# Kernel optimization log

Hardware: AMD Instinct MI355X
Metric: run time of the kernel (lower is better)

The kernel has to match this reference:

```python
"""One inference step of a 1-layer hybrid decoder trunk (Hymba-style parallel head groups).

Each layer has two pre-RMSNorm sub-layers, both modulated adaLN-style (shift, scale, gate) by a
per-sequence conditioning vector c.
  1. Token mixing with two parallel head groups that read the same normalised input.
     One combined input projection is split as [glu_a | glu_b | q | k | v | gate].
       A: Conformer convolution on 512 channels: GLU, causal depthwise conv (width 31),
          LayerNorm over channels, swish.
       B: RetNet retention with 8 heads (dk = dv = 64), rotary positions, multi-scale decay
          gamma_h = 1 - 2^(-5-h), chunkwise-recurrent form, per-head GroupNorm, swish gate.
     The two group outputs are concatenated (512 + 512) and passed through ONE output projection.
  2. Dense squared-ReLU MLP (hidden width 4*D_MODEL).
A final RMSNorm is applied after the trunk.

Inputs
  x_prompt   (BATCH, SEQ, D_MODEL)            positions 0..SEQ-1
  x_sample   (DEC_BATCH, DEC_SEQ, D_MODEL)    positions PAST_LEN..PAST_LEN+DEC_SEQ-1
  cache_conv (DEPTH, DEC_BATCH, CONV_K-1, CONV_CH)      last 30 GLU outputs (conv input rows)
  state_ret  (DEPTH, DEC_BATCH, RET_HEADS, RET_DK, RET_DV)  retention state after PAST_LEN tokens
  c_prompt   (BATCH, D_MODEL)
  c_sample   (DEC_BATCH, D_MODEL)
  followed by the weights, stacked over DEPTH, and g_final.

Returns (y_prompt, y_sample, conv_prompt, ret_prompt, conv_sample, ret_sample)
  y_prompt    (BATCH, SEQ, D_MODEL)
  y_sample    (DEC_BATCH, DEC_SEQ, D_MODEL)
  conv_prompt (DEPTH, BATCH, CONV_K-1, CONV_CH)
  ret_prompt  (DEPTH, BATCH, RET_HEADS, RET_DK, RET_DV)
  conv_sample (DEPTH, DEC_BATCH, CONV_K-1, CONV_CH)
  ret_sample  (DEPTH, DEC_BATCH, RET_HEADS, RET_DK, RET_DV)
"""
import jax, jax.numpy as jnp
from jax import lax

D_MODEL = 1024
BATCH = 8
SEQ = 2048
DEPTH = 1
DEC_BATCH = 128
DEC_SEQ = 4
PAST_LEN = 16384

CONV_CH = D_MODEL // 2
CONV_K = 31
RET_HEADS = 8
RET_W = D_MODEL - CONV_CH
RET_DK = RET_W // RET_HEADS
RET_DV = RET_W // RET_HEADS
D_IN = 2 * CONV_CH + 4 * RET_W
D_FF = 4 * D_MODEL
RET_CHUNK = 128
ROPE_THETA = 10000.0
EPS = 1e-6
N_MOD = 6


def rmsnorm(x, g):
    xf = x.astype(jnp.float32)
    y = xf * lax.rsqrt(jnp.mean(xf * xf, axis=-1, keepdims=True) + EPS)
    return (y * g.astype(jnp.float32)).astype(x.dtype)


def layernorm(x, g, b):
    xf = x.astype(jnp.float32)
    mu = jnp.mean(xf, axis=-1, keepdims=True)
    var = jnp.mean(jnp.square(xf - mu), axis=-1, keepdims=True)
    y = (xf - mu) * lax.rsqrt(var + EPS) * g.astype(jnp.float32) + b.astype(jnp.float32)
    return y.astype(x.dtype)


def rotary(x, pos):
    half = x.shape[-1] // 2
    inv = ROPE_THETA ** (-jnp.arange(half, dtype=jnp.float32) / half)
    ang = pos.astype(jnp.float32)[:, None] * inv[None, :]
    cos = jnp.cos(ang)[None, :, None, :]
    sin = jnp.sin(ang)[None, :, None, :]
    xf = x.astype(jnp.float32)
    x1, x2 = xf[..., :half], xf[..., half:]
    return jnp.concatenate([x1 * cos - x2 * sin, x1 * sin + x2 * cos], axis=-1).astype(x.dtype)


def retention_log_decay():
    return jnp.log1p(-jnp.exp2(-5.0 - jnp.arange(RET_HEADS, dtype=jnp.float32)))


def retention_chunk(S, qkv):
    q, k, v = qkv
    C = q.shape[2]
    log_g = retention_log_decay()
    idx = jnp.arange(C, dtype=jnp.float32)
    diff = idx[:, None] - idx[None, :]
    decay = jnp.where(diff >= 0, jnp.exp(log_g[:, None, None] * jnp.maximum(diff, 0.0)), 0.0)
    scores = jnp.einsum('bhid,bhjd->bhij', q, k) * decay[None]
    o_intra = jnp.einsum('bhij,bhjv->bhiv', scores, v)
    q_dec = q * jnp.exp(log_g[:, None] * (idx[None, :] + 1.0))[None, :, :, None]
    o_cross = jnp.einsum('bhid,bhdv->bhiv', q_dec, S)
    k_dec = k * jnp.exp(log_g[:, None] * (C - 1.0 - idx[None, :]))[None, :, :, None]
    S_new = jnp.exp(log_g * C)[None, :, None, None] * S + jnp.einsum('bhjd,bhjv->bhdv', k_dec, v)
    return S_new, o_intra + o_cross


def retention_scan(q, k, v, S0):
    B, L, H, _ = q.shape
    C = RET_CHUNK if L % RET_CHUNK == 0 else L
    n = L // C

    def to_chunks(t):
        return t.astype(jnp.float32).reshape(B, n, C, H, t.shape[-1]).transpose(1, 0, 3, 2, 4)

    S_fin, o = lax.scan(retention_chunk, S0.astype(jnp.float32), (to_chunks(q), to_chunks(k), to_chunks(v)))
    o = o.transpose(1, 0, 3, 2, 4).reshape(B, L, H, RET_DV)
    return o, S_fin


def decoder_layer(x, c, conv_hist, ret_state, pos0, w_ada, b_ada, g_mix, w_in, conv_w, conv_b,
                  conv_ln_g, conv_ln_b, ret_ln_g, ret_ln_b, w_out, g_ffn, w_ff1, w_ff2):
    B, L, _ = x.shape
    mod = jax.nn.silu(c) @ w_ada + b_ada
    sh1, sc1, gt1, sh2, sc2, gt2 = [m[:, None, :] for m in jnp.split(mod, N_MOD, axis=-1)]

    h = rmsnorm(x, g_mix) * (1 + sc1) + sh1
    proj = h @ w_in
    cuts = [CONV_CH, 2 * CONV_CH, 2 * CONV_CH + RET_W, 2 * CONV_CH + 2 * RET_W, 2 * CONV_CH + 3 * RET_W]
    a, b, q, k, v, g = jnp.split(proj, cuts, axis=-1)

    u = a * jax.nn.sigmoid(b)
    u_ext = jnp.concatenate([conv_hist.astype(u.dtype), u], axis=1)
    dw = lax.conv_general_dilated(u_ext, conv_w[:, None, :].astype(u.dtype), window_strides=(1,),
                                  padding='VALID', dimension_numbers=('NWC', 'WIO', 'NWC'),
                                  feature_group_count=CONV_CH) + conv_b
    conv_out = jax.nn.silu(layernorm(dw, conv_ln_g, conv_ln_b))
    new_hist = u_ext[:, L:]

    pos = pos0 + jnp.arange(L)
    q = rotary(q.reshape(B, L, RET_HEADS, RET_DK), pos) * (RET_DK ** -0.5)
    k = rotary(k.reshape(B, L, RET_HEADS, RET_DK), pos)
    v = v.reshape(B, L, RET_HEADS, RET_DV)
    o, new_state = retention_scan(q, k, v, ret_state)
    o = layernorm(o, ret_ln_g.reshape(RET_HEADS, RET_DV), ret_ln_b.reshape(RET_HEADS, RET_DV))
    ret_out = o.astype(x.dtype).reshape(B, L, RET_W) * jax.nn.silu(g)

    mix = jnp.concatenate([conv_out, ret_out], axis=-1) @ w_out
    x = x + gt1 * mix

    h2 = rmsnorm(x, g_ffn) * (1 + sc2) + sh2
    ff = jnp.square(jax.nn.relu(h2 @ w_ff1)) @ w_ff2
    x = x + gt2 * ff
    return x, new_hist, new_state.astype(ret_state.dtype)


def setup_inputs(seed: int = 0) -> dict:
    key = jax.random.key(seed)
    ks = jax.random.split(key, 24)
    f32 = jnp.float32

    def nrm(k, shape, scale):
        return jax.random.normal(k, shape, f32) * scale

    return {
        'x_prompt': nrm(ks[0], (BATCH, SEQ, D_MODEL), 1.0),
        'x_sample': nrm(ks[1], (DEC_BATCH, DEC_SEQ, D_MODEL), 1.0),
        'cache_conv': nrm(ks[2], (DEPTH, DEC_BATCH, CONV_K - 1, CONV_CH), 0.5),
        'state_ret': nrm(ks[3], (DEPTH, DEC_BATCH, RET_HEADS, RET_DK, RET_DV), 1.0),
        'c_prompt': nrm(ks[4], (BATCH, D_MODEL), 1.0),
        'c_sample': nrm(ks[5], (DEC_BATCH, D_MODEL), 1.0),
        'w_ada': nrm(ks[6], (DEPTH, D_MODEL, N_MOD * D_MODEL), 0.5 * D_MODEL ** -0.5),
        'b_ada': nrm(ks[7], (DEPTH, N_MOD * D_MODEL), 0.02),
        'g_mix': 1.0 + nrm(ks[8], (DEPTH, D_MODEL), 0.02),
        'w_in': nrm(ks[9], (DEPTH, D_MODEL, D_IN), D_MODEL ** -0.5),
        'conv_w': nrm(ks[10], (DEPTH, CONV_K, CONV_CH), CONV_K ** -0.5),
        'conv_b': nrm(ks[11], (DEPTH, CONV_CH), 0.02),
        'conv_ln_g': 1.0 + nrm(ks[12], (DEPTH, CONV_CH), 0.02),
        'conv_ln_b': nrm(ks[13], (DEPTH, CONV_CH), 0.02),
        'ret_ln_g': 1.0 + nrm(ks[14], (DEPTH, RET_W), 0.02),
        'ret_ln_b': nrm(ks[15], (DEPTH, RET_W), 0.02),
        'w_out': nrm(ks[16], (DEPTH, D_MODEL, D_MODEL), D_MODEL ** -0.5),
        'g_ffn': 1.0 + nrm(ks[17], (DEPTH, D_MODEL), 0.02),
        'w_ff1': nrm(ks[18], (DEPTH, D_MODEL, D_FF), D_MODEL ** -0.5),
        'w_ff2': nrm(ks[19], (DEPTH, D_FF, D_MODEL), D_FF ** -0.5),
        'g_final': 1.0 + nrm(ks[20], (D_MODEL,), 0.02),
    }


def reference(x_prompt, x_sample, cache_conv, state_ret, c_prompt, c_sample, w_ada, b_ada, g_mix,
              w_in, conv_w, conv_b, conv_ln_g, conv_ln_b, ret_ln_g, ret_ln_b, w_out, g_ffn,
              w_ff1, w_ff2, g_final):
    hp, hs = x_prompt, x_sample
    bp = x_prompt.shape[0]
    conv_p, ret_p, conv_s, ret_s = [], [], [], []
    for l in range(DEPTH):
        params = (w_ada[l], b_ada[l], g_mix[l], w_in[l], conv_w[l], conv_b[l], conv_ln_g[l],
                  conv_ln_b[l], ret_ln_g[l], ret_ln_b[l], w_out[l], g_ffn[l], w_ff1[l], w_ff2[l])
        zero_hist = jnp.zeros((bp, CONV_K - 1, CONV_CH), x_prompt.dtype)
        zero_state = jnp.zeros((bp, RET_HEADS, RET_DK, RET_DV), state_ret.dtype)
        hp, cp, rp = decoder_layer(hp, c_prompt, zero_hist, zero_state, 0, *params)
        hs, cs, rs = decoder_layer(hs, c_sample, cache_conv[l], state_ret[l], PAST_LEN, *params)
        conv_p.append(cp)
        ret_p.append(rp)
        conv_s.append(cs)
        ret_s.append(rs)
    y_prompt = rmsnorm(hp, g_final)
    y_sample = rmsnorm(hs, g_final)
    return (y_prompt, y_sample, jnp.stack(conv_p), jnp.stack(ret_p), jnp.stack(conv_s), jnp.stack(ret_s))
```

## Files before the change

kernel.hip:

```cpp
#include <hip/hip_runtime.h>
#include <hip/hip_cooperative_groups.h>
#include <cstdio>
#include <cstdint>
namespace pg8 {
#define PG8_LAS __attribute__((address_space(3)))
typedef unsigned short bf16_t;
typedef short bf16x8 __attribute__((ext_vector_type(8)));
typedef float f32x4 __attribute__((ext_vector_type(4)));
typedef unsigned u32x4 __attribute__((ext_vector_type(4)));
constexpr int BM = 256, BK = 64, HALF = 128, HTB = HALF * BK * 2  , STAGE_BYTES = 8 * HTB, NXCD = 8, WGM = 8;

__host__ __device__ __forceinline__ int lds_byte(int r, int c) { const int st = (r >> 4) * 2 + (c >> 5), rr = r & 15, cc = c & 31, ob = rr * 64 + cc * 2; return st * 1024 + (ob ^ (((ob >> 9) & 1) << 5)); }
__host__ __device__ __forceinline__ void stage_rc(int b, int& R, int& C) { const int st = b / 1024, sb = b % 1024, swz = sb ^ (((sb >> 9) & 1) << 5); R = (st >> 1) * 16 + swz / 64; C = (st & 1) * 32 + (swz % 64) / 2; }
__host__ __device__ __forceinline__ int perm32(int rho) { const int n = rho >> 4, i = rho & 15; return 8 * (i >> 2) + 4 * n + (i & 3); }

struct Unit { int pm, pn; };
struct Gemm { const bf16_t* A; const bf16_t* Bt; int M, N, K; };

struct StaticOrder {
    int nM, nN, nwg, G, c;
    __host__ __device__ void init(int M, int N, int G_, int c_) { nM = M / BM; nN = N / BM; nwg = nM * nN; G = G_; c = c_; }
    __host__ __device__ bool next(int i, Unit& u) const {
        const long L = (long)i * G + c; if (L >= nwg) return false;
        int wgid = (int)L; { const int q = nwg / NXCD, r = nwg % NXCD, xcd = wgid % NXCD, off = wgid / NXCD; wgid = (xcd < r ? xcd * (q + 1) : r * (q + 1) + (xcd - r) * q) + off; }
        const int nig = WGM * nN, gid = wgid / nig, fm = gid * WGM, gsz = (nM - fm) < WGM ? (nM - fm) : WGM;
        u.pm = fm + ((wgid % nig) % gsz); u.pn = (wgid % nig) / gsz; return true;
    }
    __device__ __forceinline__ void a_ready(const Unit&) const {}
    __device__ __forceinline__ void done(const Unit&) const {}
};

__device__ __forceinline__ unsigned cvt_pk_bf16(float lo, float hi) { unsigned r; asm volatile("v_cvt_pk_bf16_f32 %0, %1, %2" : "=v"(r) : "v"(lo), "v"(hi)); return r; }
typedef float f32x2 __attribute__((ext_vector_type(2)));
__device__ __forceinline__ float sigmoid_f(float x) { return __builtin_amdgcn_rcpf(1.0f + __expf(-x)); }
__device__ __forceinline__ int bidx_of_row(int r) { return r < 16384 ? (r >> 11) : 8 + ((r - 16384) >> 2); }
__device__ __forceinline__ int posidx_of_row(int r) { return r < 16384 ? (r & 2047) : 2048 + ((r - 16384) & 3); }

struct EpiIn {
    static constexpr bool PERM = true, AFTER_DRAIN = false;
    bf16_t *U, *Q, *Kb, *V, *G; const float* cosT; const float* sinT;
    __device__ __forceinline__ void operator()(const f32x4 (&acc)[2][2][4][2], const Unit& u, int wr, int wc, int fr, int fq) const {
        const int row0 = u.pm * BM + wr * 64 + fr; const int o0 = wc * 32 + 8 * fq; const int pn = u.pn;
        if (pn < 4) {
#pragma unroll
            for (int ai = 0; ai < 2; ++ai)
#pragma unroll
                for (int m = 0; m < 4; ++m) { const int r = row0 + ai * HALF + m * 16;
                    const f32x4 a0 = acc[ai][0][m][0], a1 = acc[ai][0][m][1], b0 = acc[ai][1][m][0], b1 = acc[ai][1][m][1];
                    u32x4 w; w.x = cvt_pk_bf16(a0[0] * sigmoid_f(b0[0]), a0[1] * sigmoid_f(b0[1])); w.y = cvt_pk_bf16(a0[2] * sigmoid_f(b0[2]), a0[3] * sigmoid_f(b0[3]));
                    w.z = cvt_pk_bf16(a1[0] * sigmoid_f(b1[0]), a1[1] * sigmoid_f(b1[1])); w.w = cvt_pk_bf16(a1[2] * sigmoid_f(b1[2]), a1[3] * sigmoid_f(b1[3]));
                    *(u32x4*)(U + (size_t)r * 512 + 128 * pn + o0) = w; }
        } else if (pn < 8) {
            const bool isq = pn < 6; bf16_t* base = isq ? Q : Kb; const float sc = isq ? 0.125f : 1.0f;
            const int colb = (4 * ((pn - 4) & 1) + wc) * 64 + 8 * fq;
#pragma unroll
            for (int ai = 0; ai < 2; ++ai)
#pragma unroll
                for (int m = 0; m < 4; ++m) { const int r = row0 + ai * HALF + m * 16; const int pi = posidx_of_row(r);
                    const f32x4 c0 = *(const f32x4*)(cosT + pi * 32 + 8 * fq), c1 = *(const f32x4*)(cosT + pi * 32 + 8 * fq + 4);
                    const f32x4 s0 = *(const f32x4*)(sinT + pi * 32 + 8 * fq), s1 = *(const f32x4*)(sinT + pi * 32 + 8 * fq + 4);
                    const f32x4 x10 = acc[ai][0][m][0], x11 = acc[ai][0][m][1], x20 = acc[ai][1][m][0], x21 = acc[ai][1][m][1];
                    const f32x4 p0 = (x10 * c0 - x20 * s0) * sc, p1 = (x11 * c1 - x21 * s1) * sc, q0 = (x10 * s0 + x20 * c0) * sc, q1 = (x11 * s1 + x21 * c1) * sc;
                    u32x4 w; w.x = cvt_pk_bf16(p0[0], p0[1]); w.y = cvt_pk_bf16(p0[2], p0[3]); w.z = cvt_pk_bf16(p1[0], p1[1]); w.w = cvt_pk_bf16(p1[2], p1[3]);
                    *(u32x4*)(base + (size_t)r * 512 + colb) = w;
                    w.x = cvt_pk_bf16(q0[0], q0[1]); w.y = cvt_pk_bf16(q0[2], q0[3]); w.z = cvt_pk_bf16(q1[0], q1[1]); w.w = cvt_pk_bf16(q1[2], q1[3]);
                    *(u32x4*)(base + (size_t)r * 512 + colb + 32) = w; }
        } else {
            const bool isg = pn >= 10; bf16_t* base = isg ? G : V; const int colb = 256 * ((pn - 8) & 1) + o0;
#pragma unroll
            for (int ai = 0; ai < 2; ++ai)
#pragma unroll
                for (int m = 0; m < 4; ++m) { const int r = row0 + ai * HALF + m * 16;
#pragma unroll
                    for (int bj = 0; bj < 2; ++bj) { f32x4 v0 = acc[ai][bj][m][0], v1 = acc[ai][bj][m][1];
                        if (isg) {
#pragma unroll
                            for (int e = 0; e < 4; ++e) { v0[e] = v0[e] * sigmoid_f(v0[e]); v1[e] = v1[e] * sigmoid_f(v1[e]); } }
                        u32x4 w; w.x = cvt_pk_bf16(v0[0], v0[1]); w.y = cvt_pk_bf16(v0[2], v0[3]); w.z = cvt_pk_bf16(v1[0], v1[1]); w.w = cvt_pk_bf16(v1[2], v1[3]);
                        *(u32x4*)(base + (size_t)r * 512 + colb + bj * HALF) = w; } }
        }
    }
};

struct EpiRes {
    static constexpr bool PERM = false, AFTER_DRAIN = false;
    const float* xp; const float* xs; float* out; const float* gate;
    __device__ __forceinline__ void operator()(const f32x4 (&acc)[2][2][4][2], const Unit& u, int wr, int wc, int fr, int fq) const {
        const int col0 = u.pn * BM + wc * 32 + 4 * fq;
#pragma unroll
        for (int ai = 0; ai < 2; ++ai)
#pragma unroll
            for (int m = 0; m < 4; ++m) { const int r = u.pm * BM + ai * HALF + wr * 64 + m * 16 + fr;
                const float* xr = r < 16384 ? xp + (size_t)r * 1024 : xs + (size_t)(r - 16384) * 1024; const float* gr = gate + (size_t)bidx_of_row(r) * 6144;
#pragma unroll
                for (int bj = 0; bj < 2; ++bj)
#pragma unroll
                    for (int n = 0; n < 2; ++n) { const int c = col0 + bj * HALF + n * 16;
                        const f32x4 xv = *(const f32x4*)(xr + c), gv = *(const f32x4*)(gr + c);
                        *(f32x4*)(out + (size_t)r * 1024 + c) = xv + gv * acc[ai][bj][m][n]; } }
    }
};

struct EpiFF1 {
    static constexpr bool PERM = true, AFTER_DRAIN = false;
    bf16_t* H;
    __device__ __forceinline__ void operator()(const f32x4 (&acc)[2][2][4][2], const Unit& u, int wr, int wc, int fr, int fq) const {
        const int row0 = u.pm * BM + wr * 64 + fr; const int col0 = u.pn * BM + wc * 32 + 8 * fq;
#pragma unroll
        for (int ai = 0; ai < 2; ++ai)
#pragma unroll
            for (int m = 0; m < 4; ++m) { bf16_t* rowp = H + (size_t)(row0 + ai * HALF + m * 16) * 4096 + col0;
#pragma unroll
                for (int bj = 0; bj < 2; ++bj) { f32x4 v0 = acc[ai][bj][m][0], v1 = acc[ai][bj][m][1];
#pragma unroll
                    for (int e = 0; e < 4; ++e) { const float a = fmaxf(v0[e], 0.f), b = fmaxf(v1[e], 0.f); v0[e] = a * a; v1[e] = b * b; }
                    u32x4 w; w.x = cvt_pk_bf16(v0[0], v0[1]); w.y = cvt_pk_bf16(v0[2], v0[3]); w.z = cvt_pk_bf16(v1[0], v1[1]); w.w = cvt_pk_bf16(v1[2], v1[3]);
                    *(u32x4*)(rowp + bj * HALF) = w; } }
    }
};

template <class Epi, class Sched, bool ALIGN_EPI = false, bool SP2 = false>
__device__ __forceinline__ void gemm_phase(PG8_LAS unsigned char* lds, const Gemm g, const Sched& S, const Epi& E) {
    const int tid = threadIdx.x, wid = __builtin_amdgcn_readfirstlane(tid >> 6), lane = tid & 63, wr = wid >> 2, wc = wid & 3, fr = lane & 15, fq = lane >> 4;
    const int K = g.K, nt = K / BK;
    unsigned voffA[2], voffB[2];
#pragma unroll
    for (int i = 0; i < 2; ++i) { int R, C; stage_rc(tid * 16 + i * 8192, R, C); const int Rb = Epi::PERM ? ((R & ~31) + perm32(R & 31)) : R;
        voffA[i] = (unsigned)(R * K + C) * 2u; voffB[i] = (unsigned)(Rb * K + C) * 2u; }
    const size_t kstep = (size_t)(BK * 2);
    const size_t hstep = (size_t)HALF * K * 2;
    const size_t tstep = 2 * hstep;
    const unsigned ldsw = (unsigned)wid * 1024u;
    const int aoff = lds_byte(wr * 64 + fr, fq * 8), boff = lds_byte(wc * 32 + fr, fq * 8);
#define PG8_SA(b, h) (((b) * 2 + (h)) * HTB)
#define PG8_SB(b, h) ((4 + (b) * 2 + (h)) * HTB)
#define PG8_STAGE(bufoff, gbase, voff) do { _Pragma("unroll") for (int _i = 0; _i < 2; ++_i) \
        __builtin_amdgcn_global_load_lds((const unsigned*)((const char*)(gbase) + (voff)[_i]), (PG8_LAS unsigned*)(lds + (bufoff) + ldsw + _i * 8192), 16, 0, 0); } while (0)
#define PG8_LDA(dst, b, h) do { _Pragma("unroll") for (int m = 0; m < 4; ++m) _Pragma("unroll") for (int k = 0; k < 2; ++k) dst[m][k] = *(const PG8_LAS bf16x8*)(lds + PG8_SA(b, h) + aoff + m * 2048 + k * 1024); } while (0)
#define PG8_LDB(dst, b, h) do { _Pragma("unroll") for (int n = 0; n < 2; ++n) _Pragma("unroll") for (int k = 0; k < 2; ++k) dst[n][k] = *(const PG8_LAS bf16x8*)(lds + PG8_SB(b, h) + boff + n * 2048 + k * 1024); } while (0)
#define PG8_MMA(ai, bj, At, Bt) do { __builtin_amdgcn_s_setprio(1); _Pragma("unroll") for (int m = 0; m < 4; ++m) _Pragma("unroll") for (int n = 0; n < 2; ++n) _Pragma("unroll") for (int k = 0; k < 2; ++k) \
        acc[ai][bj][m][n] = __builtin_amdgcn_mfma_f32_16x16x32_bf16(Bt[n][k], At[m][k], acc[ai][bj][m][n], 0, 0, 0); __builtin_amdgcn_s_setprio(0); } while (0)
#define PG8_WAIT_V(n) asm volatile("s_waitcnt vmcnt(" #n ")" ::: "memory")
#define PG8_WAIT_L(n) asm volatile("s_waitcnt lgkmcnt(" #n ")" ::: "memory")
#define PG8_BAR __builtin_amdgcn_s_barrier()
#define PG8_SCHED __builtin_amdgcn_sched_barrier(0)
    Unit cur, nxt; int ui = 0;
    if (!S.next(0, cur)) return;
    f32x4 acc[2][2][4][2];
#pragma unroll
    for (int a = 0; a < 2; ++a)
#pragma unroll
        for (int b = 0; b < 2; ++b)
#pragma unroll
            for (int m = 0; m < 4; ++m)
#pragma unroll
                for (int n = 0; n < 2; ++n) acc[a][b][m][n] = (f32x4){0.f, 0.f, 0.f, 0.f};
    bf16x8 At[4][2], B0[2][2], B1[2][2];
    const char* cA = (const char*)g.A + (size_t)cur.pm * tstep; const char* cB = (const char*)g.Bt + (size_t)cur.pn * tstep;
    S.a_ready(cur);
    if constexpr (SP2) {
        PG8_STAGE(PG8_SB(0, 0), cB, voffB); PG8_STAGE(PG8_SB(0, 1), cB + hstep, voffB); PG8_STAGE(PG8_SA(0, 0), cA, voffA); PG8_STAGE(PG8_SA(0, 1), cA + hstep, voffA);
        if (wr == 1) PG8_BAR;
        PG8_WAIT_V(2); PG8_BAR;
        PG8_STAGE(PG8_SB(1, 0), cB + kstep, voffB); PG8_STAGE(PG8_SA(1, 0), cA + kstep, voffA); PG8_STAGE(PG8_SB(1, 1), cB + hstep + kstep, voffB);
        PG8_WAIT_V(6); PG8_BAR;
    } else {
        PG8_STAGE(PG8_SB(0, 0), cB, voffB); PG8_STAGE(PG8_SA(0, 0), cA, voffA); PG8_STAGE(PG8_SB(0, 1), cB + hstep, voffB); PG8_STAGE(PG8_SA(0, 1), cA + hstep, voffA);
        if (wr == 1) PG8_BAR;
        PG8_WAIT_V(4); PG8_BAR;
        PG8_STAGE(PG8_SB(1, 0), cB + kstep, voffB); PG8_STAGE(PG8_SA(1, 0), cA + kstep, voffA); PG8_STAGE(PG8_SB(1, 1), cB + hstep + kstep, voffB);
        PG8_WAIT_V(6); PG8_BAR;
    }
    for (;;) {
        const bool has_next = S.next(ui + 1, nxt);
        const char* nA = has_next ? (const char*)g.A + (size_t)nxt.pm * tstep : cA; const char* nB = has_next ? (const char*)g.Bt + (size_t)nxt.pn * tstep : cB;
        for (int t = 0; t < nt; t += 2) {
            const bool last = (t == nt - 2);
            const char* a1 = cA + (size_t)(t + 1) * kstep;
            const char* a2 = last ? nA : cA + (size_t)(t + 2) * kstep; const char* b2 = last ? nB : cB + (size_t)(t + 2) * kstep;
            const char* a3 = a2 + kstep; const char* b3 = b2 + kstep;
            if (last && has_next) S.a_ready(nxt);
            if constexpr (SP2) {
            PG8_LDB(B0, 0, 0); PG8_LDB(B1, 0, 1); PG8_SCHED; PG8_LDA(At, 0, 0); PG8_STAGE(PG8_SA(1, 1), a1 + hstep, voffA);
            PG8_WAIT_V(8); PG8_WAIT_L(0); PG8_BAR; PG8_MMA(0, 0, At, B0); PG8_MMA(0, 1, At, B1); PG8_BAR; PG8_SCHED;
            PG8_LDA(At, 0, 1); PG8_STAGE(PG8_SB(0, 0), b2, voffB); PG8_STAGE(PG8_SB(0, 1), b2 + hstep, voffB); PG8_STAGE(PG8_SA(0, 0), a2, voffA);
            PG8_WAIT_V(8); PG8_WAIT_L(0); PG8_BAR; PG8_MMA(1, 0, At, B0); PG8_MMA(1, 1, At, B1); PG8_BAR; PG8_SCHED;
            PG8_LDB(B0, 1, 0); PG8_LDB(B1, 1, 1); PG8_SCHED; PG8_LDA(At, 1, 0); PG8_STAGE(PG8_SA(0, 1), a2 + hstep, voffA);
            PG8_WAIT_V(8); PG8_WAIT_L(0); PG8_BAR; PG8_MMA(0, 0, At, B0); PG8_MMA(0, 1, At, B1); PG8_BAR; PG8_SCHED;
            PG8_LDA(At, 1, 1); PG8_STAGE(PG8_SB(1, 0), b3, voffB); PG8_STAGE(PG8_SB(1, 1), b3 + hstep, voffB); PG8_STAGE(PG8_SA(1, 0), a3, voffA);
            PG8_WAIT_V(8); PG8_WAIT_L(0); PG8_BAR; PG8_MMA(1, 0, At, B0); PG8_MMA(1, 1, At, B1); PG8_BAR; PG8_SCHED;
            } else {
            PG8_LDB(B0, 0, 0); PG8_SCHED; PG8_LDA(At, 0, 0); PG8_STAGE(PG8_SA(1, 1), a1 + hstep, voffA);
            PG8_WAIT_L(8); PG8_BAR; PG8_WAIT_L(0); PG8_MMA(0, 0, At, B0); PG8_BAR; PG8_SCHED;
            PG8_LDB(B1, 0, 1); PG8_STAGE(PG8_SB(0, 0), b2, voffB);
            PG8_BAR; PG8_WAIT_L(0); PG8_MMA(0, 1, At, B1); PG8_BAR;
            PG8_LDA(At, 0, 1); PG8_STAGE(PG8_SA(0, 0), a2, voffA);
            PG8_BAR; PG8_WAIT_L(0); PG8_MMA(1, 0, At, B0); PG8_BAR; PG8_SCHED;
            PG8_STAGE(PG8_SB(0, 1), b2 + hstep, voffB);
            PG8_WAIT_V(6); PG8_BAR; PG8_MMA(1, 1, At, B1); PG8_BAR;
            PG8_LDB(B0, 1, 0); PG8_SCHED; PG8_LDA(At, 1, 0); PG8_STAGE(PG8_SA(0, 1), a2 + hstep, voffA);
            PG8_WAIT_L(8); PG8_BAR; PG8_WAIT_L(0); PG8_MMA(0, 0, At, B0); PG8_BAR; PG8_SCHED;
            PG8_LDB(B1, 1, 1); PG8_STAGE(PG8_SB(1, 0), b3, voffB);
            PG8_BAR; PG8_WAIT_L(0); PG8_MMA(0, 1, At, B1); PG8_BAR;
            PG8_LDA(At, 1, 1); PG8_STAGE(PG8_SA(1, 0), a3, voffA);
            PG8_BAR; PG8_WAIT_L(0); PG8_MMA(1, 0, At, B0); PG8_BAR; PG8_SCHED;
            PG8_STAGE(PG8_SB(1, 1), b3 + hstep, voffB);
            PG8_WAIT_V(6); PG8_BAR; PG8_MMA(1, 1, At, B1); PG8_BAR;
            }
        }
        if constexpr (ALIGN_EPI) { if (wr == 0) PG8_BAR; }
        if constexpr (!Epi::AFTER_DRAIN) { E(acc, cur, wr, wc, fr, fq); S.done(cur); }
        if (!has_next) break;
#pragma unroll
        for (int a = 0; a < 2; ++a)
#pragma unroll
            for (int b = 0; b < 2; ++b)
#pragma unroll
                for (int m = 0; m < 4; ++m)
#pragma unroll
                    for (int n = 0; n < 2; ++n) acc[a][b][m][n] = (f32x4){0.f, 0.f, 0.f, 0.f};
        cur = nxt; cA = nA; cB = nB; ++ui;
        if constexpr (ALIGN_EPI) { if (wr == 1) PG8_BAR; }
    }
    PG8_WAIT_V(0);
    if constexpr (!ALIGN_EPI) { if (wr == 0) PG8_BAR; }
    PG8_BAR;
    if constexpr (Epi::AFTER_DRAIN) { E.fused(acc, cur, wr, wc, fr, fq, lds, wid, lane); S.done(cur); }
#undef PG8_SA
#undef PG8_SB
#undef PG8_STAGE
#undef PG8_LDA
#undef PG8_LDB
#undef PG8_MMA
#undef PG8_WAIT_V
#undef PG8_WAIT_L
#undef PG8_BAR
#undef PG8_SCHED
}
}
namespace cg = cooperative_groups;
#define LAS __attribute__((address_space(3)))
#define DI __device__ __forceinline__
typedef unsigned short bf16;
typedef float f32x4 __attribute__((ext_vector_type(4)));
typedef float f32x16 __attribute__((ext_vector_type(16)));
typedef short bf16x8 __attribute__((ext_vector_type(8)));
typedef unsigned u32x4 __attribute__((ext_vector_type(4)));
typedef unsigned u32x2 __attribute__((ext_vector_type(2)));

#ifndef MK_ONE_LAUNCH
#define MK_ONE_LAUNCH 1
#endif
constexpr int NPHASE = 10;
constexpr int D = 1024, MP = 16384, MS = 512, M = MP + MS, DIN = 3072, FF = 4096, NB = 136, NMOD = 6144;
constexpr float EPS = 1e-6f;
constexpr size_t MiB = 1u << 20;
constexpr size_t SZ512 = (size_t)M * 512 * 2;
constexpr size_t WS_WIN = 1 * MiB, WS_WOUT = 7 * MiB, WS_W1 = 9 * MiB, WS_W2 = 17 * MiB, WS_MOD = 25 * MiB, WS_COS = 29 * MiB, WS_SIN = 29 * MiB + 512 * 1024, WS_XN = 30 * MiB;
constexpr size_t WS_U = 63 * MiB, WS_Q = WS_U + SZ512, WS_K = WS_Q + SZ512, WS_V = WS_K + SZ512, WS_G = WS_V + SZ512, WS_MIX = WS_G + SZ512, WS_L = WS_MIX + (size_t)M * 1024 * 2, WS_H = 63 * MiB;
constexpr size_t WS_END = WS_L + 16 * MiB;
static_assert(WS_XN + (size_t)M * D * 2 <= WS_U && WS_H + (size_t)M * FF * 2 <= 256 * MiB && WS_END <= 256 * MiB, "d_ws map");
constexpr size_t OUT_Y = 0, OUT_CONVP = (size_t)M * D, OUT_RETP = OUT_CONVP + 8 * 30 * 512, OUT_CONVS = OUT_RETP + 8 * 8 * 4096, OUT_RETS = OUT_CONVS + 128 * 30 * 512, OUT_END = OUT_RETS + (size_t)128 * 8 * 4096;
constexpr int LDS_BYTES = 147456;

__device__ const double INV_FREQ[32] = {1.0, 0.7498942093324559, 0.5623413251903491, 0.4216965034285822, 0.31622776601683794, 0.23713737056616552, 0.1778279410038923, 0.1333521432163324, 0.1, 0.07498942093324558, 0.05623413251903491, 0.042169650342858224, 0.03162277660168379, 0.023713737056616554, 0.01778279410038923, 0.01333521432163324, 0.01, 0.007498942093324558, 0.005623413251903491, 0.004216965034285823, 0.0031622776601683794, 0.0023713737056616554, 0.0017782794100389228, 0.001333521432163324, 0.001, 0.0007498942093324559, 0.0005623413251903491, 0.00042169650342858224, 0.00031622776601683794, 0.00023713737056616554, 0.00017782794100389227, 0.0001333521432163324};
__device__ const float LOG2G[8] = {-0.04580368961312479f, -0.02272007650008353f, -0.011315313227834146f, -0.005646563141142063f, -0.0028205190623786626f, -0.0014095702546713536f, -0.0007046129765893727f, -0.0003522634716290214f};

#define LDS_WAIT() asm volatile("s_waitcnt lgkmcnt(0)" ::: "memory")
DI unsigned f2bf(float f) { unsigned u = __builtin_bit_cast(unsigned, f); return (u + 0x7fffu + ((u >> 16) & 1u)) >> 16; }
DI unsigned pk2(float lo, float hi) { return f2bf(lo) | (f2bf(hi) << 16); }
DI float bf2f(unsigned h) { return __builtin_bit_cast(float, h << 16); }
DI float bflo(unsigned w) { return __builtin_bit_cast(float, w << 16); }
DI float bfhi(unsigned w) { return __builtin_bit_cast(float, w & 0xffff0000u); }
DI float sigm(float x) { return __builtin_amdgcn_rcpf(1.0f + __expf(-x)); }
DI float ex2(float x) { return __builtin_amdgcn_exp2f(x); }
DI float wave_sum(float v) {
#pragma unroll
    for (int o = 1; o < 64; o <<= 1) v += __shfl_xor(v, o);
    return v;
}
DI float sum16(float v) { v += __shfl_xor(v, 1); v += __shfl_xor(v, 2); v += __shfl_xor(v, 4); v += __shfl_xor(v, 8); return v; }

struct Args { const float* in[21]; float* out; unsigned char* ws; int ph_lo, ph_hi; };
struct Ctx {
    LAS unsigned char* lds; int tid, lane, wave, G, bid;
    const float *xp, *xs, *cache, *state, *cp, *cs, *w_ada, *b_ada, *g_mix, *w_in, *conv_w, *conv_b, *cln_g, *cln_b, *rln_g, *rln_b, *w_out, *g_ffn, *w_ff1, *w_ff2, *g_fin;
    float* out; bf16 *Wt_in, *Wt_out, *Wt_1, *Wt_2, *XN, *U, *Q, *K, *V, *Gt, *MIX, *H; float *MOD, *cosT, *sinT, *L;
};

DI f32x4 tile16(const LAS bf16* A, int lda, const LAS bf16* Bt, int ldb, int m0, int n0, int K, int lane) {
    const int r = lane & 15, q = lane >> 4; f32x4 acc = {0.f, 0.f, 0.f, 0.f};
    const LAS bf16* ap = A + (m0 + r) * lda + q * 8; const LAS bf16* bp = Bt + (n0 + r) * ldb + q * 8;
    for (int k = 0; k < K; k += 32) { const bf16x8 a = *(const LAS bf16x8*)(ap + k); const bf16x8 b = *(const LAS bf16x8*)(bp + k); acc = __builtin_amdgcn_mfma_f32_16x16x32_bf16(a, b, acc, 0, 0, 0); }
    return acc;
}

DI int win_dest_row(int c0) {
    if (c0 < 512) return 256 * (c0 >> 7) + (c0 & 127);
    if (c0 < 1024) { const int c = c0 - 512; return 256 * (c >> 7) + 128 + (c & 127); }
    if (c0 < 2048) { const int grp = (c0 - 1024) >> 9, c = (c0 - 1024) & 511, head = c >> 6, half = (c >> 5) & 1; return 256 * (4 + 2 * grp + (head >> 2)) + 128 * half + 32 * (head & 3); }
    return c0;
}
DI void p0_transpose_item(const float* W, int K, int N, bf16* WT, bool win, LAS float* scr, int item, int lane) {
    const int nblk = N / 32, kb = item / nblk, nb = item % nblk, k0 = 64 * kb, n0 = 32 * nb;
    const int drow = win ? win_dest_row(n0) : n0;
#pragma unroll 8
    for (int i = 0; i < 32; ++i) { const int kk = 2 * i + (lane >> 5); scr[kk * 33 + (lane & 31)] = W[(size_t)(k0 + kk) * N + n0 + (lane & 31)]; }
    LDS_WAIT();
    const int c = lane & 7;
#pragma unroll
    for (int j = 0; j < 4; ++j) { const int n = (lane >> 3) + 8 * j; const LAS float* s = scr + (8 * c) * 33 + n;
        u32x4 o; o.x = pk2(s[0 * 33], s[1 * 33]); o.y = pk2(s[2 * 33], s[3 * 33]); o.z = pk2(s[4 * 33], s[5 * 33]); o.w = pk2(s[6 * 33], s[7 * 33]);
        *(u32x4*)(WT + (size_t)(drow + n) * K + k0 + 8 * c) = o; }
    LDS_WAIT();
}
DI void p0_mod(const Ctx& F) {
    for (int cb = F.bid; cb < 192; cb += F.G) {
    const int n0 = 32 * cb; LAS float* OUT = (LAS float*)F.lds;
    const int r32 = F.lane & 31, hi = F.lane >> 5, k0 = F.wave * 128 + 8 * hi;
    f32x16 acc[5];
#pragma unroll
    for (int mt = 0; mt < 5; ++mt)
#pragma unroll
        for (int i = 0; i < 16; ++i) acc[mt][i] = 0.f;
    const float* crow[5];
#pragma unroll
    for (int mt = 0; mt < 5; ++mt) { const int r = mt * 32 + r32; crow[mt] = (r < 8 ? F.cp + (size_t)r * D : F.cs + (size_t)((r < NB ? r : 8) - 8) * D) + k0; }
    const bool v4 = (128 + r32) < NB;
#pragma unroll 1
    for (int kh = 0; kh < 2; ++kh) {
        float bw[4][8];
#pragma unroll
        for (int ks = 0; ks < 4; ++ks)
#pragma unroll
            for (int j = 0; j < 8; ++j) bw[ks][j] = F.w_ada[(size_t)(k0 + (kh * 4 + ks) * 16 + j) * NMOD + n0 + r32];
#pragma unroll
        for (int ks = 0; ks < 4; ++ks) {
            bf16x8 b;
#pragma unroll
            for (int j = 0; j < 8; ++j) b[j] = (short)f2bf(bw[ks][j]);
            f32x4 x0[5], x1[5];
#pragma unroll
            for (int mt = 0; mt < 5; ++mt) { x0[mt] = *(const f32x4*)(crow[mt] + (kh * 4 + ks) * 16); x1[mt] = *(const f32x4*)(crow[mt] + (kh * 4 + ks) * 16 + 4); }
#pragma unroll
            for (int mt = 0; mt < 5; ++mt) { bf16x8 a;
#pragma unroll
                for (int j = 0; j < 4; ++j) { a[j] = (short)f2bf(x0[mt][j] * sigm(x0[mt][j])); a[4 + j] = (short)f2bf(x1[mt][j] * sigm(x1[mt][j])); }
                if (mt == 4 && !v4) a = (bf16x8){0, 0, 0, 0, 0, 0, 0, 0};
                acc[mt] = __builtin_amdgcn_mfma_f32_32x32x16_bf16(a, b, acc[mt], 0, 0, 0); }
        }
    }
    for (int w = 0; w < 8; ++w) {
        if (F.wave == w) {
#pragma unroll
            for (int mt = 0; mt < 5; ++mt)
#pragma unroll
                for (int i = 0; i < 16; ++i) { const int row = mt * 32 + (i & 3) + 8 * (i >> 2) + 4 * hi; const float prev = (w == 0) ? 0.f : OUT[row * 32 + r32]; OUT[row * 32 + r32] = prev + acc[mt][i]; }
        }
        __syncthreads();
    }
    for (int i = F.tid; i < NB * 32; i += 512) { const int r = i >> 5, c = i & 31; F.MOD[(size_t)r * NMOD + n0 + c] = OUT[i] + F.b_ada[n0 + c]; }
    __syncthreads();
    }
}
constexpr int I_IN = (D / 64) * (DIN / 32), I_O = (D / 64) * (D / 32), I_1 = (D / 64) * (FF / 32), I_2 = (FF / 64) * (D / 32), NITEMS = I_IN + I_O + I_1 + I_2;
constexpr int EARLY_ITEMS = 1024;
DI void transpose_items(const Ctx& F, int first, int last, int gw, int ngw) {
    LAS float* scr = (LAS float*)(F.lds + F.wave * 16384);
    for (int it = first + gw; it < last; it += ngw) { int r = it;
        if (r < I_IN) { p0_transpose_item(F.w_in, D, DIN, F.Wt_in, true, scr, r, F.lane); continue; } r -= I_IN;
        if (r < I_O) { p0_transpose_item(F.w_out, D, D, F.Wt_out, false, scr, r, F.lane); continue; } r -= I_O;
        if (r < I_1) { p0_transpose_item(F.w_ff1, D, FF, F.Wt_1, false, scr, r, F.lane); continue; } r -= I_1;
        p0_transpose_item(F.w_ff2, FF, D, F.Wt_2, false, scr, r, F.lane); }
}
DI void p0_prologue(const Ctx& F) {
    if (F.G == 256) { if (F.bid < 192) p0_mod(F); else transpose_items(F, 0, EARLY_ITEMS, (F.bid - 192) * 8 + F.wave, 64 * 8); }
    else { p0_mod(F); transpose_items(F, 0, EARLY_ITEMS, F.bid * 8 + F.wave, F.G * 8); }
}
DI void p1_tables(const Ctx& F) {
    for (int i = F.bid * 512 + F.tid; i < 2052 * 32; i += F.G * 512) { const int p = i >> 5, d = i & 31; const double pos = p < 2048 ? (double)p : (double)(16384 + (p - 2048));
        double rev = pos * INV_FREQ[d] * 0.15915494309189535; rev -= floor(rev); const float fr = (float)rev; F.cosT[i] = __builtin_amdgcn_cosf(fr); F.sinT[i] = __builtin_amdgcn_sinf(fr); }
    transpose_items(F, EARLY_ITEMS, NITEMS, F.bid * 8 + F.wave, F.G * 8);
}

DI void modnorm_phase(const Ctx& F, const float* x0, const float* x1, const float* g, int sh_off, int sc_off) {
    const int gw = F.bid * 8 + F.wave, NGW = F.G * 8;
    for (int m0 = gw * 4; m0 < M; m0 += NGW * 4) {
        f32x4 v[4][4];
#pragma unroll
        for (int rr = 0; rr < 4; ++rr) { const int m = m0 + rr; const float* xrow = m < MP ? x0 + (size_t)m * D : x1 + (size_t)(m - MP) * D; const f32x4* xr = (const f32x4*)xrow + F.lane;
#pragma unroll
            for (int j = 0; j < 4; ++j) v[rr][j] = xr[64 * j]; }
#pragma unroll
        for (int rr = 0; rr < 4; ++rr) { const int m = m0 + rr; const float* mod = F.MOD + (size_t)pg8::bidx_of_row(m) * NMOD; float s = 0.f;
#pragma unroll
            for (int j = 0; j < 4; ++j) s += (v[rr][j].x * v[rr][j].x + v[rr][j].y * v[rr][j].y) + (v[rr][j].z * v[rr][j].z + v[rr][j].w * v[rr][j].w);
            const float rstd = 1.0f / sqrtf(wave_sum(s) * (1.f / D) + EPS);
            u32x2* o8 = (u32x2*)(F.XN + (size_t)m * D) + F.lane;
#pragma unroll
            for (int j = 0; j < 4; ++j) { const f32x4 gv = ((const f32x4*)g)[F.lane + 64 * j], sh = ((const f32x4*)(mod + sh_off))[F.lane + 64 * j], sc = ((const f32x4*)(mod + sc_off))[F.lane + 64 * j];
                const f32x4 y = v[rr][j] * rstd * gv * (sc + 1.0f) + sh; u32x2 w; w.x = pk2(y.x, y.y); w.y = pk2(y.z, y.w); o8[64 * j] = w; } }
    }
}
DI void final_norm_phase(const Ctx& F) {
    const int gw = F.bid * 8 + F.wave, NGW = F.G * 8;
    f32x4 gf[4];
#pragma unroll
    for (int j = 0; j < 4; ++j) gf[j] = ((const f32x4*)F.g_fin)[F.lane + 64 * j];
    for (int m0 = gw * 4; m0 < M; m0 += NGW * 4) {
        f32x4 v[4][4];
#pragma unroll
        for (int rr = 0; rr < 4; ++rr) { f32x4* xr = (f32x4*)(F.out + (size_t)(m0 + rr) * D) + F.lane;
#pragma unroll
            for (int j = 0; j < 4; ++j) v[rr][j] = xr[64 * j]; }
#pragma unroll
        for (int rr = 0; rr < 4; ++rr) { f32x4* xr = (f32x4*)(F.out + (size_t)(m0 + rr) * D) + F.lane; float s = 0.f;
#pragma unroll
            for (int j = 0; j < 4; ++j) s += (v[rr][j].x * v[rr][j].x + v[rr][j].y * v[rr][j].y) + (v[rr][j].z * v[rr][j].z + v[rr][j].w * v[rr][j].w);
            const float rstd = 1.0f / sqrtf(wave_sum(s) * (1.f / D) + EPS);
#pragma unroll
            for (int j = 0; j < 4; ++j) xr[64 * j] = v[rr][j] * rstd * gf[j]; }
    }
}

DI void ret_local_unit(const Ctx& F, int uid) {
    const int b = uid >> 7, h = (uid >> 4) & 7, n = uid & 15, row0 = b * 2048 + n * 128; const float lg = LOG2G[h];
    LAS bf16* KT = (LAS bf16*)F.lds; LAS bf16* VT = (LAS bf16*)(F.lds + 17408);
    { const int j = F.tid >> 2, d0 = (F.tid & 3) * 16; const float f = ex2(lg * (float)(127 - j));
      const u32x4* kp = (const u32x4*)(F.K + (size_t)(row0 + j) * 512 + h * 64 + d0); const u32x4* vp = (const u32x4*)(F.V + (size_t)(row0 + j) * 512 + h * 64 + d0);
      const u32x4 k0 = kp[0], k1 = kp[1], v0 = vp[0], v1 = vp[1];
#pragma unroll
      for (int e = 0; e < 4; ++e) {
          KT[(d0 + 2 * e) * 136 + j] = (bf16)f2bf(bflo(k0[e]) * f); KT[(d0 + 2 * e + 1) * 136 + j] = (bf16)f2bf(bfhi(k0[e]) * f);
          KT[(d0 + 8 + 2 * e) * 136 + j] = (bf16)f2bf(bflo(k1[e]) * f); KT[(d0 + 8 + 2 * e + 1) * 136 + j] = (bf16)f2bf(bfhi(k1[e]) * f);
          VT[(d0 + 2 * e) * 136 + j] = (bf16)(v0[e] & 0xffffu); VT[(d0 + 2 * e + 1) * 136 + j] = (bf16)(v0[e] >> 16);
          VT[(d0 + 8 + 2 * e) * 136 + j] = (bf16)(v1[e] & 0xffffu); VT[(d0 + 8 + 2 * e + 1) * 136 + j] = (bf16)(v1[e] >> 16); } }
    __syncthreads();
    const int r = F.lane & 15, q = F.lane >> 4;
#pragma unroll
    for (int t2 = 0; t2 < 2; ++t2) { const int t = 2 * F.wave + t2, m0 = (t >> 2) * 16, n0 = (t & 3) * 16; const f32x4 acc = tile16(KT, 136, VT, 136, m0, n0, 128, F.lane);
#pragma unroll
        for (int i = 0; i < 4; ++i) F.L[(size_t)uid * 4096 + (m0 + 4 * q + i) * 64 + n0 + r] = acc[i]; }
    __syncthreads();
}
DI void conv_ln_store(const Ctx& F, const LAS float* dwrow, bf16* dst) {
    const f32x4 a = *(const LAS f32x4*)(dwrow + F.lane * 8), b = *(const LAS f32x4*)(dwrow + F.lane * 8 + 4);
    const float mean = wave_sum((a.x + a.y) + (a.z + a.w) + (b.x + b.y) + (b.z + b.w)) * (1.f / 512);
    const f32x4 da = a - mean, db = b - mean;
    const float var = wave_sum((da.x * da.x + da.y * da.y) + (da.z * da.z + da.w * da.w) + (db.x * db.x + db.y * db.y) + (db.z * db.z + db.w * db.w)) * (1.f / 512);
    const float rstd = 1.0f / sqrtf(var + EPS);
    const f32x4 g0 = *(const f32x4*)(F.cln_g + F.lane * 8), g1 = *(const f32x4*)(F.cln_g + F.lane * 8 + 4), b0 = *(const f32x4*)(F.cln_b + F.lane * 8), b1 = *(const f32x4*)(F.cln_b + F.lane * 8 + 4);
    f32x4 y0 = da * rstd * g0 + b0, y1 = db * rstd * g1 + b1;
#pragma unroll
    for (int e = 0; e < 4; ++e) { y0[e] = y0[e] * sigm(y0[e]); y1[e] = y1[e] * sigm(y1[e]); }
    u32x4 w; w.x = pk2(y0[0], y0[1]); w.y = pk2(y0[2], y0[3]); w.z = pk2(y1[0], y1[1]); w.w = pk2(y1[2], y1[3]);
    *(u32x4*)(dst + F.lane * 8) = w;
}
DI void conv_prompt_unit(const Ctx& F, int cid, const float (&w)[31], float bias) {
    const int b = cid >> 6, t0 = (cid & 63) * 32, ch = F.tid;
    LAS bf16* Us = (LAS bf16*)F.lds; LAS float* DW = (LAS float*)(F.lds + 63488);
    for (int c = F.tid; c < 62 * 64; c += 512) { const int row = c >> 6, cc = c & 63, t = t0 - 30 + row; u32x4 v = {0u, 0u, 0u, 0u};
        if (t >= 0) v = *(const u32x4*)(F.U + (size_t)(b * 2048 + t) * 512 + cc * 8);
        *(LAS u32x4*)(Us + row * 512 + cc * 8) = v; }
    __syncthreads();
#pragma unroll 1
    for (int tb = 0; tb < 4; ++tb) { float acc[8];
#pragma unroll
        for (int o = 0; o < 8; ++o) acc[o] = bias;
#pragma unroll
        for (int jj = 0; jj < 38; ++jj) { const float x = bf2f(Us[(tb * 8 + jj) * 512 + ch]);
#pragma unroll
            for (int o = 0; o < 8; ++o) { const int j = jj - o; if (j >= 0 && j < 31) acc[o] += w[j] * x; } }
#pragma unroll
        for (int o = 0; o < 8; ++o) DW[(tb * 8 + o) * 512 + ch] = acc[o]; }
    if (t0 == 2016) {
#pragma unroll 1
        for (int i = 0; i < 30; ++i) F.out[OUT_CONVP + (size_t)(b * 30 + i) * 512 + ch] = bf2f(Us[(32 + i) * 512 + ch]); }
    __syncthreads();
#pragma unroll 1
    for (int i = 0; i < 4; ++i) { const int tt = F.wave + 8 * i; conv_ln_store(F, DW + tt * 512, F.MIX + (size_t)(b * 2048 + t0 + tt) * 1024); }
    __syncthreads();
}
DI void conv_sample_unit(const Ctx& F, int bs, const float (&w)[31], float bias) {
    const int ch = F.tid; LAS float* DW = (LAS float*)F.lds;
    float ext[34];
#pragma unroll
    for (int i = 0; i < 30; ++i) ext[i] = F.cache[(size_t)(bs * 30 + i) * 512 + ch];
#pragma unroll
    for (int t = 0; t < 4; ++t) ext[30 + t] = bf2f(F.U[(size_t)(MP + bs * 4 + t) * 512 + ch]);
#pragma unroll
    for (int t = 0; t < 4; ++t) { float a = bias;
#pragma unroll
        for (int j = 0; j < 31; ++j) a += w[j] * ext[t + j];
        DW[t * 512 + ch] = a; }
#pragma unroll
    for (int i = 0; i < 30; ++i) F.out[OUT_CONVS + (size_t)(bs * 30 + i) * 512 + ch] = ext[4 + i];
    __syncthreads();
    if (F.wave < 4) conv_ln_store(F, DW + F.wave * 512, F.MIX + (size_t)(MP + bs * 4 + F.wave) * 1024);
    __syncthreads();
}
DI void ret_sample_unit(const Ctx& F, int unit) {
    const int bs = unit >> 3, h = unit & 7, rowb = MP + bs * 4, lane = F.lane; const float lg = LOG2G[h];
    LAS float* QT = (LAS float*)(F.lds + F.wave * 2048); LAS float* KT = QT + 256;
    float qv[4], kv[4], vv[4];
#pragma unroll
    for (int i = 0; i < 4; ++i) { const size_t o = (size_t)(rowb + i) * 512 + h * 64 + lane; qv[i] = bf2f(F.Q[o]); kv[i] = bf2f(F.K[o]); vv[i] = bf2f(F.V[o]); QT[lane * 4 + i] = qv[i]; KT[lane * 4 + i] = kv[i]; }
    LDS_WAIT();
    const float g1 = ex2(lg), g2 = ex2(2.f * lg), g3 = ex2(3.f * lg), g4 = ex2(4.f * lg);
    const float gp[4] = {1.0f, g1, g2, g3};
    float A[4][4];
#pragma unroll
    for (int i = 0; i < 4; ++i)
#pragma unroll
        for (int j = 0; j < 4; ++j) A[i][j] = (j <= i) ? wave_sum(qv[i] * kv[j]) * gp[i - j] : 0.f;
    float cross[4] = {0.f, 0.f, 0.f, 0.f};
    const float* S0 = F.state + (size_t)(bs * 8 + h) * 4096 + lane; float* S1 = F.out + OUT_RETS + (size_t)(bs * 8 + h) * 4096 + lane;
    const float kv0 = g3 * vv[0], kv1 = g2 * vv[1], kv2 = g1 * vv[2], kv3 = vv[3];
#pragma unroll 8
    for (int d = 0; d < 64; ++d) { const float s = S0[d * 64]; const f32x4 qd = *(const LAS f32x4*)(QT + d * 4), kd = *(const LAS f32x4*)(KT + d * 4);
        cross[0] += qd[0] * s; cross[1] += qd[1] * s; cross[2] += qd[2] * s; cross[3] += qd[3] * s;
        S1[d * 64] = g4 * s + kd[0] * kv0 + kd[1] * kv1 + kd[2] * kv2 + kd[3] * kv3; }
    const float gq[4] = {g1, g2, g3, g4};
    const float lng = F.rln_g[h * 64 + lane], lnb = F.rln_b[h * 64 + lane];
#pragma unroll
    for (int i = 0; i < 4; ++i) { float o = gq[i] * cross[i];
#pragma unroll
        for (int j = 0; j < 4; ++j) if (j <= i) o += A[i][j] * vv[j];
        const float mean = wave_sum(o) * (1.f / 64), dl = o - mean, var = wave_sum(dl * dl) * (1.f / 64);
        float y = dl * (1.0f / sqrtf(var + EPS)) * lng + lnb; y *= bf2f(F.Gt[(size_t)(rowb + i) * 512 + h * 64 + lane]);
        F.MIX[(size_t)(rowb + i) * 1024 + 512 + h * 64 + lane] = (bf16)f2bf(y); }
    LDS_WAIT();
}
DI void p3a_phase(const Ctx& F) {
    for (int u = F.bid; u < 1024; u += F.G) ret_local_unit(F, u);
    float w[31];
#pragma unroll
    for (int j = 0; j < 31; ++j) w[j] = F.conv_w[j * 512 + F.tid];
    const float bias = F.conv_b[F.tid];
    for (int c = F.bid; c < 512; c += F.G) conv_prompt_unit(F, c, w, bias);
    const int nconv_wg = F.G >= 256 ? 128 : F.G / 2;
    if (F.bid < nconv_wg) { for (int bs = F.bid; bs < 128; bs += nconv_wg) conv_sample_unit(F, bs, w, bias); }
    else { const int nw = (F.G - nconv_wg) * 8; for (int un = (F.bid - nconv_wg) * 8 + F.wave; un < 1024; un += nw) ret_sample_unit(F, un); }
}
DI void ret_out_unit(const Ctx& F, int uid) {
    const int b = uid >> 7, h = (uid >> 4) & 7, n = uid & 15, row0 = b * 2048 + n * 128; const float lg = LOG2G[h];
    LAS bf16* Qs = (LAS bf16*)F.lds; LAS bf16* Ks = (LAS bf16*)(F.lds + 18432); LAS bf16* Vt = (LAS bf16*)(F.lds + 36864); LAS bf16* PA = (LAS bf16*)(F.lds + 62464);
    { const int j = F.tid >> 2, d0 = (F.tid & 3) * 16; const float f = ex2(lg * (float)(j + 1));
      const size_t go = (size_t)(row0 + j) * 512 + h * 64 + d0;
      const u32x4 q0 = ((const u32x4*)(F.Q + go))[0], q1 = ((const u32x4*)(F.Q + go))[1], k0 = ((const u32x4*)(F.K + go))[0], k1 = ((const u32x4*)(F.K + go))[1], v0 = ((const u32x4*)(F.V + go))[0], v1 = ((const u32x4*)(F.V + go))[1];
      *(LAS u32x4*)(Qs + j * 72 + d0) = q0; *(LAS u32x4*)(Qs + j * 72 + d0 + 8) = q1; *(LAS u32x4*)(Ks + j * 72 + d0) = k0; *(LAS u32x4*)(Ks + j * 72 + d0 + 8) = k1;
      u32x4 a0, a1;
#pragma unroll
      for (int e = 0; e < 4; ++e) { a0[e] = pk2(bflo(q0[e]) * f, bfhi(q0[e]) * f); a1[e] = pk2(bflo(q1[e]) * f, bfhi(q1[e]) * f); }
      *(LAS u32x4*)(PA + j * 200 + 128 + d0) = a0; *(LAS u32x4*)(PA + j * 200 + 128 + d0 + 8) = a1;
#pragma unroll
      for (int e = 0; e < 4; ++e) {
          Vt[(d0 + 2 * e) * 200 + j] = (bf16)(v0[e] & 0xffffu); Vt[(d0 + 2 * e + 1) * 200 + j] = (bf16)(v0[e] >> 16);
          Vt[(d0 + 8 + 2 * e) * 200 + j] = (bf16)(v1[e] & 0xffffu); Vt[(d0 + 8 + 2 * e + 1) * 200 + j] = (bf16)(v1[e] >> 16); } }
    { const int e0 = F.tid * 8, d = F.tid >> 3, dv0 = (F.tid & 7) * 8; const float gC = ex2(lg * 128.f);
      f32x4 s0 = {0.f, 0.f, 0.f, 0.f}, s1 = {0.f, 0.f, 0.f, 0.f}; const float* Lb = F.L + (size_t)(uid - n) * 4096 + e0;
      for (int m = 0; m < n; ++m) { const f32x4 l0 = *(const f32x4*)(Lb + (size_t)m * 4096), l1 = *(const f32x4*)(Lb + (size_t)m * 4096 + 4); s0 = s0 * gC + l0; s1 = s1 * gC + l1; }
#pragma unroll
      for (int e = 0; e < 4; ++e) { Vt[(dv0 + e) * 200 + 128 + d] = (bf16)f2bf(s0[e]); Vt[(dv0 + 4 + e) * 200 + 128 + d] = (bf16)f2bf(s1[e]); }
      if (n == 15) { const f32x4 l0 = *(const f32x4*)(Lb + (size_t)15 * 4096), l1 = *(const f32x4*)(Lb + (size_t)15 * 4096 + 4);
          float* rp = F.out + OUT_RETP + (size_t)(b * 8 + h) * 4096 + e0; *(f32x4*)rp = s0 * gC + l0; *(f32x4*)(rp + 4) = s1 * gC + l1; } }
    __syncthreads();
    const int r = F.lane & 15, q = F.lane >> 4, w = F.wave;
    for (int jt = 0; jt < 8; ++jt) {
        if (jt <= w) { const f32x4 acc = tile16(Qs, 72, Ks, 72, 16 * w, 16 * jt, 64, F.lane);
#pragma unroll
            for (int i = 0; i < 4; ++i) { const int ii = 16 * w + 4 * q + i, jj = 16 * jt + r; const float p = (ii >= jj) ? acc[i] * ex2(lg * (float)(ii - jj)) : 0.f; PA[ii * 200 + jj] = (bf16)f2bf(p); } }
        else {
#pragma unroll
            for (int i = 0; i < 4; ++i) PA[(16 * w + 4 * q + i) * 200 + 16 * jt + r] = (bf16)0; }
    }
    __syncthreads();
    f32x4 o[4];
#pragma unroll
    for (int ct = 0; ct < 4; ++ct) o[ct] = tile16(PA, 200, Vt, 200, 16 * w, 16 * ct, 192, F.lane);
    float lng[4], lnb[4];
#pragma unroll
    for (int ct = 0; ct < 4; ++ct) { lng[ct] = F.rln_g[h * 64 + 16 * ct + r]; lnb[ct] = F.rln_b[h * 64 + 16 * ct + r]; }
#pragma unroll
    for (int i = 0; i < 4; ++i) { const int row = row0 + 16 * w + 4 * q + i;
        const float mean = sum16((o[0][i] + o[1][i]) + (o[2][i] + o[3][i])) * (1.f / 64);
        const float d0 = o[0][i] - mean, d1 = o[1][i] - mean, d2 = o[2][i] - mean, d3 = o[3][i] - mean;
        const float rstd = 1.0f / sqrtf(sum16((d0 * d0 + d1 * d1) + (d2 * d2 + d3 * d3)) * (1.f / 64) + EPS);
        const float dd[4] = {d0, d1, d2, d3};
#pragma unroll
        for (int ct = 0; ct < 4; ++ct) { float y = dd[ct] * rstd * lng[ct] + lnb[ct]; y *= bf2f(F.Gt[(size_t)row * 512 + h * 64 + 16 * ct + r]); F.MIX[(size_t)row * 1024 + 512 + h * 64 + 16 * ct + r] = (bf16)f2bf(y); } }
    __syncthreads();
}

template <int NKS>
DI void small_partials(const Ctx& F, const bf16* A, int lda, int arow0, const bf16* Bt, int ldb, int brow0, int brow1) {
    const int r = F.lane & 15, q = F.lane >> 4, kw0 = F.wave * NKS * 32;
    const bf16* ap = A + (size_t)(arow0 + r) * lda + kw0 + 8 * q; const bf16* b0p = Bt + (size_t)(brow0 + r) * ldb + kw0 + 8 * q; const bf16* b1p = Bt + (size_t)(brow1 + r) * ldb + kw0 + 8 * q;
    f32x4 acc[4][2];
#pragma unroll
    for (int rt = 0; rt < 4; ++rt) { acc[rt][0] = (f32x4){0.f, 0.f, 0.f, 0.f}; acc[rt][1] = (f32x4){0.f, 0.f, 0.f, 0.f}; }
#pragma unroll 1
    for (int kb = 0; kb < NKS; kb += 4) {
        bf16x8 a[4][4], b[4][2];
#pragma unroll
        for (int ks = 0; ks < 4; ++ks) {
#pragma unroll
            for (int rt = 0; rt < 4; ++rt) a[ks][rt] = *(const bf16x8*)(ap + (size_t)rt * 16 * lda + (kb + ks) * 32);
            b[ks][0] = *(const bf16x8*)(b0p + (kb + ks) * 32); b[ks][1] = *(const bf16x8*)(b1p + (kb + ks) * 32); }
#pragma unroll
        for (int ks = 0; ks < 4; ++ks)
#pragma unroll
            for (int rt = 0; rt < 4; ++rt) { acc[rt][0] = __builtin_amdgcn_mfma_f32_16x16x32_bf16(a[ks][rt], b[ks][0], acc[rt][0], 0, 0, 0); acc[rt][1] = __builtin_amdgcn_mfma_f32_16x16x32_bf16(a[ks][rt], b[ks][1], acc[rt][1], 0, 0, 0); }
    }
    LAS float* P = (LAS float*)F.lds + F.wave * 64 * 33;
#pragma unroll
    for (int rt = 0; rt < 4; ++rt)
#pragma unroll
        for (int ct = 0; ct < 2; ++ct)
#pragma unroll
            for (int i = 0; i < 4; ++i) P[(16 * rt + 4 * q + i) * 33 + 16 * ct + r] = acc[rt][ct][i];
    __syncthreads();
}
DI float red_sum(const Ctx& F, int row, int col) { const LAS float* P = (const LAS float*)F.lds + row * 33 + col; float s = 0.f;
#pragma unroll
    for (int w = 0; w < 8; ++w) s += P[w * 64 * 33];
    return s; }
DI void small_in_unit(const Ctx& F, int id) {
    const int ru = id & 7, cu = id >> 3, pn = cu >> 3, o = 16 * (cu & 7);
    small_partials<4>(F, F.XN, D, MP + 64 * ru, F.Wt_in, D, 256 * pn + o, 256 * pn + 128 + o);
    const int row = F.tid >> 3, c = (F.tid & 7) * 2, r = MP + 64 * ru + row;
    const float a0 = red_sum(F, row, c), a1 = red_sum(F, row, c + 1), b0 = red_sum(F, row, 16 + c), b1 = red_sum(F, row, 16 + c + 1);
    if (pn < 4) { *(unsigned*)(F.U + (size_t)r * 512 + 128 * pn + o + c) = pk2(a0 * sigm(b0), a1 * sigm(b1)); }
    else if (pn < 8) { const bool isq = pn < 6; bf16* base = isq ? F.Q : F.K; const float sc = isq ? 0.125f : 1.0f; const int d = (o & 31) + c, head = 4 * ((pn - 4) & 1) + (o >> 5), pi = pg8::posidx_of_row(r);
        const float c0 = F.cosT[pi * 32 + d], c1 = F.cosT[pi * 32 + d + 1], s0 = F.sinT[pi * 32 + d], s1 = F.sinT[pi * 32 + d + 1];
        *(unsigned*)(base + (size_t)r * 512 + head * 64 + d) = pk2((a0 * c0 - b0 * s0) * sc, (a1 * c1 - b1 * s1) * sc);
        *(unsigned*)(base + (size_t)r * 512 + head * 64 + 32 + d) = pk2((a0 * s0 + b0 * c0) * sc, (a1 * s1 + b1 * c1) * sc); }
    else { const bool isg = pn >= 10; bf16* base = isg ? F.Gt : F.V; const int col = 256 * ((pn - 8) & 1) + o + c;
        float v0 = a0, v1 = a1, w0 = b0, w1 = b1; if (isg) { v0 *= sigm(v0); v1 *= sigm(v1); w0 *= sigm(w0); w1 *= sigm(w1); }
        *(unsigned*)(base + (size_t)r * 512 + col) = pk2(v0, v1); *(unsigned*)(base + (size_t)r * 512 + col + 128) = pk2(w0, w1); }
    __syncthreads();
}
template <int NKS>
DI void small_res_unit(const Ctx& F, int id, const bf16* A, int lda, const bf16* Bt, const float* xs, const float* gate) {
    const int ru = id & 7, cu = id >> 3;
    small_partials<NKS>(F, A, lda, MP + 64 * ru, Bt, lda, 32 * cu, 32 * cu + 16);
    const int row = F.tid >> 3, c = (F.tid & 7) * 2, rs = 64 * ru + row, r = MP + rs; const float* gr = gate + (size_t)pg8::bidx_of_row(r) * NMOD;
#pragma unroll
    for (int t = 0; t < 2; ++t) { const int col = 32 * cu + 16 * t + c; const float v0 = red_sum(F, row, 16 * t + c), v1 = red_sum(F, row, 16 * t + c + 1);
        const float x0 = xs[(size_t)rs * D + col], x1 = xs[(size_t)rs * D + col + 1];
        F.out[(size_t)r * D + col] = x0 + gr[col] * v0; F.out[(size_t)r * D + col + 1] = x1 + gr[col + 1] * v1; }
    __syncthreads();
}
DI void small_ff1_unit(const Ctx& F, int id) {
    const int ru = id & 7, cu = id >> 3;
    small_partials<4>(F, F.XN, D, MP + 64 * ru, F.Wt_1, D, 32 * cu, 32 * cu + 16);
    const int row = F.tid >> 3, c = (F.tid & 7) * 2, r = MP + 64 * ru + row;
#pragma unroll
    for (int t = 0; t < 2; ++t) { const float v0 = fmaxf(red_sum(F, row, 16 * t + c), 0.f), v1 = fmaxf(red_sum(F, row, 16 * t + c + 1), 0.f);
        *(unsigned*)(F.H + (size_t)r * FF + 32 * cu + 16 * t + c) = pk2(v0 * v0, v1 * v1); }
    __syncthreads();
}

#define XB_TMO      128
#define XB_XCNT(j)  (256  + 64 * (j))
#define XB_XSUB(j)  (1280 + 64 * (j))
#define XB_XGEN(j)  (2304 + 64 * (j))
#define XB_TOP      3328
#define XB_TOPGEN   3392
#define XCD_BAR_WORDS 3456
#define XB_SPIN_CAP (1u << 18)

__device__ __forceinline__ unsigned xb_ld(unsigned* p)              { return __hip_atomic_load(p, __ATOMIC_RELAXED, __HIP_MEMORY_SCOPE_AGENT); }
__device__ __forceinline__ unsigned xb_add(unsigned* p, unsigned v) { return __hip_atomic_fetch_add(p, v, __ATOMIC_RELAXED, __HIP_MEMORY_SCOPE_AGENT); }
__device__ __forceinline__ unsigned xb_xcc_id() { return (unsigned)__builtin_amdgcn_s_getreg((3 << 11) | 20) & 0xFu; }
#define XB_SPIN(cond, bar) do { unsigned _sp = 0; while (cond) { __builtin_amdgcn_s_sleep(1); \
    if ((++_sp & 255u) == 0u) { if (xb_ld(&(bar)[XB_TMO])) break; if (_sp > XB_SPIN_CAP) { atomicAdd(&(bar)[XB_TMO], 1u); break; } } } } while (0)

struct XcdBarrier {
    unsigned* bar; unsigned x;
    volatile LAS unsigned* st;
};

__device__ __forceinline__ XcdBarrier xcd_barrier_post(unsigned* bar, volatile LAS unsigned* st) {
    XcdBarrier b; b.bar = bar; b.x = xb_xcc_id(); b.st = st;
    if (threadIdx.x == 0) (void)xb_add(&bar[XB_XCNT(b.x)], 1u);
    return b;
}
__device__ __forceinline__ void xcd_barrier_complete(unsigned* bar, unsigned x, unsigned& nloc, unsigned& nx) {
    const unsigned G = gridDim.x * gridDim.y * gridDim.z;
    unsigned sum, cnt, mine, sp = 0u;
    for (;;) {
        sum = 0u; cnt = 0u; mine = 0u;
#pragma unroll
        for (unsigned j = 0; j < 16; ++j) { const unsigned c = xb_ld(&bar[XB_XCNT(j)]); sum += c; cnt += (c > 0u) ? 1u : 0u; mine = (j == x) ? c : mine; }
        if (sum == G) break;
        __builtin_amdgcn_s_sleep(1);
        if ((++sp & 255u) == 0u) { if (xb_ld(&bar[XB_TMO])) break; if (sp > XB_SPIN_CAP) { atomicAdd(&bar[XB_TMO], 1u); break; } }
    }
    nloc = mine > 0u ? mine : 1u; nx = cnt > 0u ? cnt : 1u;
}

__device__ __forceinline__ void xcd_barrier(const XcdBarrier& b) {
    asm volatile("s_waitcnt vmcnt(0)" ::: "memory");
    __syncthreads();
    if (threadIdx.x == 0) {
        unsigned* bar = b.bar;
        __builtin_amdgcn_s_waitcnt(0);
        unsigned nloc = b.st[0], nx = b.st[1];
        if (nloc == 0u) { xcd_barrier_complete(bar, b.x, nloc, nx); b.st[0] = nloc; b.st[1] = nx; }
        const unsigned old = xb_add(&bar[XB_XSUB(b.x)], 1u);
        const unsigned gen = old / nloc;
        if (old + 1u == (gen + 1u) * nloc) {
            __builtin_amdgcn_fence(__ATOMIC_RELEASE, "agent");
            asm volatile("s_waitcnt vmcnt(0)" ::: "memory");
            const unsigned og = xb_add(&bar[XB_TOP], 1u);
            const unsigned tg = og / nx;
            if (og + 1u == (tg + 1u) * nx) xb_add(&bar[XB_TOPGEN], 1u);
            else XB_SPIN(xb_ld(&bar[XB_TOPGEN]) == tg, bar);
            __builtin_amdgcn_fence(__ATOMIC_ACQUIRE, "agent");
            xb_add(&bar[XB_XGEN(b.x)], 1u);
            asm volatile("s_waitcnt vmcnt(0)" ::: "memory");
        } else {
            XB_SPIN(xb_ld(&bar[XB_XGEN(b.x)]) == gen, bar);
            __builtin_amdgcn_fence(__ATOMIC_ACQUIRE, "agent");
            asm volatile("s_waitcnt vmcnt(0)" ::: "memory");
        }
    }
    __syncthreads();
}

__global__ void __launch_bounds__(512, 2) fwd_kernel(Args a) {
    extern __shared__ __attribute__((aligned(16))) unsigned char lds_raw[];
    Ctx F;
    F.lds = (LAS unsigned char*)lds_raw; F.tid = threadIdx.x; F.lane = F.tid & 63; F.wave = __builtin_amdgcn_readfirstlane(F.tid >> 6); F.G = gridDim.x; F.bid = blockIdx.x;
    F.xp = a.in[0]; F.xs = a.in[1]; F.cache = a.in[2]; F.state = a.in[3]; F.cp = a.in[4]; F.cs = a.in[5]; F.w_ada = a.in[6]; F.b_ada = a.in[7]; F.g_mix = a.in[8]; F.w_in = a.in[9]; F.conv_w = a.in[10]; F.conv_b = a.in[11];
    F.cln_g = a.in[12]; F.cln_b = a.in[13]; F.rln_g = a.in[14]; F.rln_b = a.in[15]; F.w_out = a.in[16]; F.g_ffn = a.in[17]; F.w_ff1 = a.in[18]; F.w_ff2 = a.in[19]; F.g_fin = a.in[20];
    F.out = a.out; unsigned char* ws = a.ws;
    F.Wt_in = (bf16*)(ws + WS_WIN); F.Wt_out = (bf16*)(ws + WS_WOUT); F.Wt_1 = (bf16*)(ws + WS_W1); F.Wt_2 = (bf16*)(ws + WS_W2); F.MOD = (float*)(ws + WS_MOD); F.cosT = (float*)(ws + WS_COS); F.sinT = (float*)(ws + WS_SIN);
    F.XN = (bf16*)(ws + WS_XN); F.U = (bf16*)(ws + WS_U); F.Q = (bf16*)(ws + WS_Q); F.K = (bf16*)(ws + WS_K); F.V = (bf16*)(ws + WS_V); F.Gt = (bf16*)(ws + WS_G); F.MIX = (bf16*)(ws + WS_MIX); F.L = (float*)(ws + WS_L); F.H = (bf16*)(ws + WS_H);
    if (F.tid < 8) ((volatile LAS unsigned*)(F.lds + 131072 + 64))[F.tid] = 0u;
    __syncthreads();
    XcdBarrier bar = xcd_barrier_post((unsigned*)ws, (volatile LAS unsigned*)(F.lds + 131072 + 64));
    const int lo = a.ph_lo, hi = a.ph_hi;
    if (hi > 1000) cg::this_grid().sync();
#define IN(k) (lo <= (k) && (k) < hi)
#define SEAM(k) do { if (IN(k) && IN((k) + 1)) xcd_barrier(bar); } while (0)
#ifndef PROBE_MASK
#define PROBE_MASK 0
#endif
#define REP(k) for (int rep_ = 0; rep_ < (((PROBE_MASK >> (k)) & 1) ? 2 : 1); ++rep_, (rep_ < (((PROBE_MASK >> (k)) & 1) ? 2 : 1) ? xcd_barrier(bar) : (void)0))
    if (IN(0)) REP(0) { p0_prologue(F); } SEAM(0);
#ifdef PROBE_SYNCS
    for (int i_ = 0; i_ < PROBE_SYNCS; ++i_) xcd_barrier(bar);
#endif
    if (IN(1)) REP(1) { p1_tables(F); modnorm_phase(F, F.xp, F.xs, F.g_mix, 0, 1024); } SEAM(1);
    if (IN(2)) REP(2) { pg8::Gemm g{F.XN, F.Wt_in, MP, DIN, D}; pg8::StaticOrder S; S.init(MP, DIN, F.G, F.bid); pg8::EpiIn E{F.U, F.Q, F.K, F.V, F.Gt, F.cosT, F.sinT};
        pg8::gemm_phase<pg8::EpiIn, pg8::StaticOrder, true, true>(F.lds, g, S, E);
        for (int id = F.bid; id < 768; id += F.G) small_in_unit(F, id); } SEAM(2);
    if (IN(3)) REP(3) { p3a_phase(F); } SEAM(3);
    if (IN(4)) REP(4) { for (int u = F.bid; u < 1024; u += F.G) ret_out_unit(F, u); } SEAM(4);
    if (IN(5)) REP(5) { pg8::Gemm g{F.MIX, F.Wt_out, MP, D, D}; pg8::StaticOrder S; S.init(MP, D, F.G, F.bid); pg8::EpiRes E{F.xp, F.xs, F.out, F.MOD + 2048};
        pg8::gemm_phase<pg8::EpiRes, pg8::StaticOrder, true, true>(F.lds, g, S, E);
        for (int id = F.bid; id < 256; id += F.G) small_res_unit<4>(F, id, F.MIX, D, F.Wt_out, F.xs, F.MOD + 2048); } SEAM(5);
    if (IN(6)) REP(6) { modnorm_phase(F, F.out, F.out + (size_t)MP * D, F.g_ffn, 3072, 4096); } SEAM(6);
    if (IN(7)) REP(7) { pg8::Gemm g{F.XN, F.Wt_1, MP, FF, D}; pg8::StaticOrder S; S.init(MP, FF, F.G, F.bid); pg8::EpiFF1 E{F.H};
        pg8::gemm_phase<pg8::EpiFF1, pg8::StaticOrder, true, true>(F.lds, g, S, E);
        for (int id = F.bid; id < 1024; id += F.G) small_ff1_unit(F, id); } SEAM(7);
    if (IN(8)) REP(8) { pg8::Gemm g{F.H, F.Wt_2, MP, D, FF}; pg8::StaticOrder S; S.init(MP, D, F.G, F.bid); pg8::EpiRes E{F.out, F.out + (size_t)MP * D, F.out, F.MOD + 5120};
        pg8::gemm_phase<pg8::EpiRes, pg8::StaticOrder, true, true>(F.lds, g, S, E);
        for (int id = F.bid; id < 256; id += F.G) small_res_unit<16>(F, id, F.H, FF, F.Wt_2, F.out + (size_t)MP * D, F.MOD + 5120); } SEAM(8);
    if (IN(9)) REP(9) { final_norm_phase(F); }
#undef IN
#undef SEAM
}

extern "C" void kernel_launch(void* const* d_in, const int* in_sizes, int n_in, void* d_out, int out_size, void* d_ws, size_t ws_size, hipStream_t stream) {
    static int grid = 0;
    if (grid == 0) {
        if (n_in != 21 || (size_t)out_size != OUT_END || ws_size < WS_END) { fprintf(stderr, "kernel_launch: unexpected shapes: n_in %d out %d ws %zu\n", n_in, out_size, ws_size); grid = -1; return; }
        int dev = 0, cus = 0, per_cu = 0;
        (void)hipGetDevice(&dev); (void)hipDeviceGetAttribute(&cus, hipDeviceAttributeMultiprocessorCount, dev);
        if (hipFuncSetAttribute((const void*)fwd_kernel, hipFuncAttributeMaxDynamicSharedMemorySize, LDS_BYTES) != hipSuccess) { fprintf(stderr, "kernel_launch: hipFuncSetAttribute failed\n"); grid = -1; return; }
        if (hipOccupancyMaxActiveBlocksPerMultiprocessor(&per_cu, (const void*)fwd_kernel, 512, LDS_BYTES) != hipSuccess || per_cu < 1) { fprintf(stderr, "kernel_launch: occupancy query says %d\n", per_cu); per_cu = 1; }
        (void)hipGetLastError();
        grid = cus * per_cu;
    }
    if (grid < 0) return;
    if (hipMemsetAsync(d_ws, 0, 16384, stream) != hipSuccess) { fprintf(stderr, "kernel_launch: hipMemsetAsync failed\n"); return; }
    Args a{};
    for (int i = 0; i < 21; ++i) a.in[i] = (const float*)d_in[i];
    a.out = (float*)d_out; a.ws = (unsigned char*)d_ws;
#if MK_ONE_LAUNCH
    a.ph_lo = 0; a.ph_hi = NPHASE;
    void* args[] = {&a};
    hipError_t e = hipLaunchCooperativeKernel((const void*)fwd_kernel, dim3(grid), dim3(512), args, LDS_BYTES, stream);
    if (e != hipSuccess) fprintf(stderr, "cooperative launch failed: %s (grid %d)\n", hipGetErrorString(e), grid);
#else
    for (int p = 0; p < NPHASE; ++p) { a.ph_lo = p; a.ph_hi = p + 1; hipLaunchKernelGGL(fwd_kernel, dim3(grid), dim3(512), LDS_BYTES, stream, a); }
#endif
}
```

Baseline: 796.6 us.

## Fuse FFN RMSNorm/modulation into out-proj and FF1 epilogues, restructure retention output

Removes the standalone FFN modnorm phase and its grid barrier. The out-projection epilogue now writes the residual, a scaled bf16 pre-norm input for FF1 and per-row partial sums of squares. FF1 applies the RMS scale and a precomputed per-batch shift bias (shift times W1) in its epilogue. Retention output is processed in quads of four chunks with a register-carried state and prefetch, which replaces redundant recurrence loads. Adds workspace buffers, an extra bias GEMM and a numerics change, since normalisation is applied after the matmul, plus a PERM layout change in EpiRes.

```diff
diff --git a/kernel.hip b/kernel.hip
--- a/kernel.hip
+++ b/kernel.hip
@@ -8,6 +8,7 @@
 typedef short bf16x8 __attribute__((ext_vector_type(8)));
 typedef float f32x4 __attribute__((ext_vector_type(4)));
 typedef unsigned u32x4 __attribute__((ext_vector_type(4)));
+typedef unsigned u32x2 __attribute__((ext_vector_type(2)));
 constexpr int BM = 256, BK = 64, HALF = 128, HTB = HALF * BK * 2  , STAGE_BYTES = 8 * HTB, NXCD = 8, WGM = 8;
 
 __host__ __device__ __forceinline__ int lds_byte(int r, int c) { const int st = (r >> 4) * 2 + (c >> 5), rr = r & 15, cc = c & 31, ob = rr * 64 + cc * 2; return st * 1024 + (ob ^ (((ob >> 9) & 1) << 5)); }
@@ -83,10 +84,10 @@
 };
 
 struct EpiRes {
-    static constexpr bool PERM = false, AFTER_DRAIN = false;
+    static constexpr bool PERM = true, AFTER_DRAIN = false;
     const float* xp; const float* xs; float* out; const float* gate;
     __device__ __forceinline__ void operator()(const f32x4 (&acc)[2][2][4][2], const Unit& u, int wr, int wc, int fr, int fq) const {
-        const int col0 = u.pn * BM + wc * 32 + 4 * fq;
+        const int col0 = u.pn * BM + wc * 32 + 8 * fq;
 #pragma unroll
         for (int ai = 0; ai < 2; ++ai)
 #pragma unroll
@@ -95,23 +96,55 @@
 #pragma unroll
                 for (int bj = 0; bj < 2; ++bj)
 #pragma unroll
-                    for (int n = 0; n < 2; ++n) { const int c = col0 + bj * HALF + n * 16;
+                    for (int n = 0; n < 2; ++n) { const int c = col0 + bj * HALF + n * 4;
                         const f32x4 xv = *(const f32x4*)(xr + c), gv = *(const f32x4*)(gr + c);
                         *(f32x4*)(out + (size_t)r * 1024 + c) = xv + gv * acc[ai][bj][m][n]; } }
     }
 };
 
+struct EpiOutZ {
+    static constexpr bool PERM = true, AFTER_DRAIN = false;
+    const float* xp; float* out; const float* mod; const float* gffn; bf16_t* Z; float* ssq;
+    __device__ __forceinline__ void operator()(const f32x4 (&acc)[2][2][4][2], const Unit& u, int wr, int wc, int fr, int fq) const {
+        const int col0 = u.pn * BM + wc * 32 + 8 * fq; const float* mr = mod + (size_t)(u.pm >> 3) * 6144;
+        f32x4 gt[2][2], gs[2][2];
+#pragma unroll
+        for (int bj = 0; bj < 2; ++bj)
+#pragma unroll
+            for (int n = 0; n < 2; ++n) { const int c = col0 + bj * HALF + n * 4; gt[bj][n] = *(const f32x4*)(mr + 2048 + c); gs[bj][n] = *(const f32x4*)(gffn + c) * (*(const f32x4*)(mr + 4096 + c) + 1.0f); }
+#pragma unroll
+        for (int ai = 0; ai < 2; ++ai)
+#pragma unroll
+            for (int m = 0; m < 4; ++m) { const int r = u.pm * BM + ai * HALF + wr * 64 + m * 16 + fr; float q = 0.f;
+#pragma unroll
+                for (int bj = 0; bj < 2; ++bj) { const size_t o = (size_t)r * 1024 + col0 + bj * HALF;
+                    const f32x4 x10 = *(const f32x4*)(xp + o) + gt[bj][0] * acc[ai][bj][m][0], x11 = *(const f32x4*)(xp + o + 4) + gt[bj][1] * acc[ai][bj][m][1];
+                    *(f32x4*)(out + o) = x10; *(f32x4*)(out + o + 4) = x11;
+                    q += ((x10[0] * x10[0] + x10[1] * x10[1]) + (x10[2] * x10[2] + x10[3] * x10[3])) + ((x11[0] * x11[0] + x11[1] * x11[1]) + (x11[2] * x11[2] + x11[3] * x11[3]));
+                    const f32x4 z0 = x10 * gs[bj][0], z1 = x11 * gs[bj][1]; u32x4 w; w.x = cvt_pk_bf16(z0[0], z0[1]); w.y = cvt_pk_bf16(z0[2], z0[3]); w.z = cvt_pk_bf16(z1[0], z1[1]); w.w = cvt_pk_bf16(z1[2], z1[3]);
+                    *(u32x4*)(Z + o) = w; }
+                q += __shfl_xor(q, 16); q += __shfl_xor(q, 32);
+                if (fq == 0) ssq[(size_t)r * 16 + u.pn * 4 + wc] = q; }
+    }
+};
+
 struct EpiFF1 {
     static constexpr bool PERM = true, AFTER_DRAIN = false;
-    bf16_t* H;
+    bf16_t* H; const float* ssq; const float* bias2;
     __device__ __forceinline__ void operator()(const f32x4 (&acc)[2][2][4][2], const Unit& u, int wr, int wc, int fr, int fq) const {
-        const int row0 = u.pm * BM + wr * 64 + fr; const int col0 = u.pn * BM + wc * 32 + 8 * fq;
+        const int row0 = u.pm * BM + wr * 64 + fr; const int col0 = u.pn * BM + wc * 32 + 8 * fq; const float* br = bias2 + (size_t)(u.pm >> 3) * 4096 + col0;
+        f32x4 bv[2][2];
+#pragma unroll
+        for (int bj = 0; bj < 2; ++bj) { bv[bj][0] = *(const f32x4*)(br + bj * HALF); bv[bj][1] = *(const f32x4*)(br + bj * HALF + 4); }
 #pragma unroll
         for (int ai = 0; ai < 2; ++ai)
 #pragma unroll
-            for (int m = 0; m < 4; ++m) { bf16_t* rowp = H + (size_t)(row0 + ai * HALF + m * 16) * 4096 + col0;
-#pragma unroll
-                for (int bj = 0; bj < 2; ++bj) { f32x4 v0 = acc[ai][bj][m][0], v1 = acc[ai][bj][m][1];
+            for (int m = 0; m < 4; ++m) { const int r = row0 + ai * HALF + m * 16; bf16_t* rowp = H + (size_t)r * 4096 + col0;
+                const f32x4* sp = (const f32x4*)(ssq + (size_t)r * 16); const f32x4 s0 = sp[0], s1 = sp[1], s2 = sp[2], s3 = sp[3];
+                const float tot = ((s0[0] + s0[1]) + (s0[2] + s0[3])) + ((s1[0] + s1[1]) + (s1[2] + s1[3])) + ((s2[0] + s2[1]) + (s2[2] + s2[3])) + ((s3[0] + s3[1]) + (s3[2] + s3[3]));
+                const float rstd = 1.0f / sqrtf(tot * (1.0f / 1024.0f) + 1e-6f);
+#pragma unroll
+                for (int bj = 0; bj < 2; ++bj) { f32x4 v0 = acc[ai][bj][m][0] * rstd + bv[bj][0], v1 = acc[ai][bj][m][1] * rstd + bv[bj][1];
 #pragma unroll
                     for (int e = 0; e < 4; ++e) { const float a = fmaxf(v0[e], 0.f), b = fmaxf(v1[e], 0.f); v0[e] = a * a; v1[e] = b * b; }
                     u32x4 w; w.x = cvt_pk_bf16(v0[0], v0[1]); w.y = cvt_pk_bf16(v0[2], v0[3]); w.z = cvt_pk_bf16(v1[0], v1[1]); w.w = cvt_pk_bf16(v1[2], v1[3]);
@@ -259,6 +292,8 @@
 constexpr size_t WS_WIN = 1 * MiB, WS_WOUT = 7 * MiB, WS_W1 = 9 * MiB, WS_W2 = 17 * MiB, WS_MOD = 25 * MiB, WS_COS = 29 * MiB, WS_SIN = 29 * MiB + 512 * 1024, WS_XN = 30 * MiB;
 constexpr size_t WS_U = 63 * MiB, WS_Q = WS_U + SZ512, WS_K = WS_Q + SZ512, WS_V = WS_K + SZ512, WS_G = WS_V + SZ512, WS_MIX = WS_G + SZ512, WS_L = WS_MIX + (size_t)M * 1024 * 2, WS_H = 63 * MiB;
 constexpr size_t WS_END = WS_L + 16 * MiB;
+constexpr size_t WS_SH2B = 512 * 1024, WS_BIAS2 = 212 * MiB, WS_SSQ = 216 * MiB, WS_SSQS = 218 * MiB;
+static_assert(WS_END <= WS_BIAS2 && WS_SSQ + (size_t)MP * 16 * 4 <= WS_SSQS, "d_ws map 2");
 static_assert(WS_XN + (size_t)M * D * 2 <= WS_U && WS_H + (size_t)M * FF * 2 <= 256 * MiB && WS_END <= 256 * MiB, "d_ws map");
 constexpr size_t OUT_Y = 0, OUT_CONVP = (size_t)M * D, OUT_RETP = OUT_CONVP + 8 * 30 * 512, OUT_CONVS = OUT_RETP + 8 * 8 * 4096, OUT_RETS = OUT_CONVS + 128 * 30 * 512, OUT_END = OUT_RETS + (size_t)128 * 8 * 4096;
 constexpr int LDS_BYTES = 147456;
@@ -285,7 +320,7 @@
 struct Ctx {
     LAS unsigned char* lds; int tid, lane, wave, G, bid;
     const float *xp, *xs, *cache, *state, *cp, *cs, *w_ada, *b_ada, *g_mix, *w_in, *conv_w, *conv_b, *cln_g, *cln_b, *rln_g, *rln_b, *w_out, *g_ffn, *w_ff1, *w_ff2, *g_fin;
-    float* out; bf16 *Wt_in, *Wt_out, *Wt_1, *Wt_2, *XN, *U, *Q, *K, *V, *Gt, *MIX, *H; float *MOD, *cosT, *sinT, *L;
+    float* out; bf16 *Wt_in, *Wt_out, *Wt_1, *Wt_2, *XN, *U, *Q, *K, *V, *Gt, *MIX, *H; float *MOD, *cosT, *sinT, *L, *BIAS2, *SSQ, *SSQS; bf16* SH2B;
 };
 
 DI f32x4 tile16(const LAS bf16* A, int lda, const LAS bf16* Bt, int ldb, int m0, int n0, int K, int lane) {
@@ -304,8 +339,11 @@
 DI void p0_transpose_item(const float* W, int K, int N, bf16* WT, bool win, LAS float* scr, int item, int lane) {
     const int nblk = N / 32, kb = item / nblk, nb = item % nblk, k0 = 64 * kb, n0 = 32 * nb;
     const int drow = win ? win_dest_row(n0) : n0;
-#pragma unroll 8
-    for (int i = 0; i < 32; ++i) { const int kk = 2 * i + (lane >> 5); scr[kk * 33 + (lane & 31)] = W[(size_t)(k0 + kk) * N + n0 + (lane & 31)]; }
+    float tv[32];
+#pragma unroll
+    for (int i = 0; i < 32; ++i) tv[i] = W[(size_t)(k0 + 2 * i + (lane >> 5)) * N + n0 + (lane & 31)];
+#pragma unroll
+    for (int i = 0; i < 32; ++i) scr[(2 * i + (lane >> 5)) * 33 + (lane & 31)] = tv[i];
     LDS_WAIT();
     const int c = lane & 7;
 #pragma unroll
@@ -380,6 +418,7 @@
 DI void p1_tables(const Ctx& F) {
     for (int i = F.bid * 512 + F.tid; i < 2052 * 32; i += F.G * 512) { const int p = i >> 5, d = i & 31; const double pos = p < 2048 ? (double)p : (double)(16384 + (p - 2048));
         double rev = pos * INV_FREQ[d] * 0.15915494309189535; rev -= floor(rev); const float fr = (float)rev; F.cosT[i] = __builtin_amdgcn_cosf(fr); F.sinT[i] = __builtin_amdgcn_sinf(fr); }
+    for (int i = F.bid * 512 + F.tid; i < 192 * 512; i += F.G * 512) { const int r = i >> 9, k = (i & 511) * 2; unsigned w = 0u; if (r < NB) w = pk2(F.MOD[(size_t)r * NMOD + 3072 + k], F.MOD[(size_t)r * NMOD + 3072 + k + 1]); *(unsigned*)(F.SH2B + (size_t)r * D + k) = w; }
     transpose_items(F, EARLY_ITEMS, NITEMS, F.bid * 8 + F.wave, F.G * 8);
 }
 
@@ -542,54 +581,73 @@
     if (F.bid < nconv_wg) { for (int bs = F.bid; bs < 128; bs += nconv_wg) conv_sample_unit(F, bs, w, bias); }
     else { const int nw = (F.G - nconv_wg) * 8; for (int un = (F.bid - nconv_wg) * 8 + F.wave; un < 1024; un += nw) ret_sample_unit(F, un); }
 }
-DI void ret_out_unit(const Ctx& F, int uid) {
-    const int b = uid >> 7, h = (uid >> 4) & 7, n = uid & 15, row0 = b * 2048 + n * 128; const float lg = LOG2G[h];
+DI void ret_out_quad(const Ctx& F, int qd) {
+    const int bh = qd >> 2, n0 = 4 * (qd & 3), b = bh >> 3, h = bh & 7; const float lg = LOG2G[h], gC = ex2(lg * 128.f);
     LAS bf16* Qs = (LAS bf16*)F.lds; LAS bf16* Ks = (LAS bf16*)(F.lds + 18432); LAS bf16* Vt = (LAS bf16*)(F.lds + 36864); LAS bf16* PA = (LAS bf16*)(F.lds + 62464);
-    { const int j = F.tid >> 2, d0 = (F.tid & 3) * 16; const float f = ex2(lg * (float)(j + 1));
-      const size_t go = (size_t)(row0 + j) * 512 + h * 64 + d0;
-      const u32x4 q0 = ((const u32x4*)(F.Q + go))[0], q1 = ((const u32x4*)(F.Q + go))[1], k0 = ((const u32x4*)(F.K + go))[0], k1 = ((const u32x4*)(F.K + go))[1], v0 = ((const u32x4*)(F.V + go))[0], v1 = ((const u32x4*)(F.V + go))[1];
-      *(LAS u32x4*)(Qs + j * 72 + d0) = q0; *(LAS u32x4*)(Qs + j * 72 + d0 + 8) = q1; *(LAS u32x4*)(Ks + j * 72 + d0) = k0; *(LAS u32x4*)(Ks + j * 72 + d0 + 8) = k1;
-      u32x4 a0, a1;
-#pragma unroll
-      for (int e = 0; e < 4; ++e) { a0[e] = pk2(bflo(q0[e]) * f, bfhi(q0[e]) * f); a1[e] = pk2(bflo(q1[e]) * f, bfhi(q1[e]) * f); }
-      *(LAS u32x4*)(PA + j * 200 + 128 + d0) = a0; *(LAS u32x4*)(PA + j * 200 + 128 + d0 + 8) = a1;
-#pragma unroll
-      for (int e = 0; e < 4; ++e) {
-          Vt[(d0 + 2 * e) * 200 + j] = (bf16)(v0[e] & 0xffffu); Vt[(d0 + 2 * e + 1) * 200 + j] = (bf16)(v0[e] >> 16);
-          Vt[(d0 + 8 + 2 * e) * 200 + j] = (bf16)(v1[e] & 0xffffu); Vt[(d0 + 8 + 2 * e + 1) * 200 + j] = (bf16)(v1[e] >> 16); } }
-    { const int e0 = F.tid * 8, d = F.tid >> 3, dv0 = (F.tid & 7) * 8; const float gC = ex2(lg * 128.f);
-      f32x4 s0 = {0.f, 0.f, 0.f, 0.f}, s1 = {0.f, 0.f, 0.f, 0.f}; const float* Lb = F.L + (size_t)(uid - n) * 4096 + e0;
-      for (int m = 0; m < n; ++m) { const f32x4 l0 = *(const f32x4*)(Lb + (size_t)m * 4096), l1 = *(const f32x4*)(Lb + (size_t)m * 4096 + 4); s0 = s0 * gC + l0; s1 = s1 * gC + l1; }
-#pragma unroll
-      for (int e = 0; e < 4; ++e) { Vt[(dv0 + e) * 200 + 128 + d] = (bf16)f2bf(s0[e]); Vt[(dv0 + 4 + e) * 200 + 128 + d] = (bf16)f2bf(s1[e]); }
-      if (n == 15) { const f32x4 l0 = *(const f32x4*)(Lb + (size_t)15 * 4096), l1 = *(const f32x4*)(Lb + (size_t)15 * 4096 + 4);
-          float* rp = F.out + OUT_RETP + (size_t)(b * 8 + h) * 4096 + e0; *(f32x4*)rp = s0 * gC + l0; *(f32x4*)(rp + 4) = s1 * gC + l1; } }
-    __syncthreads();
+    const int j = F.tid >> 2, d0 = (F.tid & 3) * 16, e0 = F.tid * 8, sd = F.tid >> 3, dv0 = (F.tid & 7) * 8;
     const int r = F.lane & 15, q = F.lane >> 4, w = F.wave;
-    for (int jt = 0; jt < 8; ++jt) {
-        if (jt <= w) { const f32x4 acc = tile16(Qs, 72, Ks, 72, 16 * w, 16 * jt, 64, F.lane);
-#pragma unroll
-            for (int i = 0; i < 4; ++i) { const int ii = 16 * w + 4 * q + i, jj = 16 * jt + r; const float p = (ii >= jj) ? acc[i] * ex2(lg * (float)(ii - jj)) : 0.f; PA[ii * 200 + jj] = (bf16)f2bf(p); } }
-        else {
-#pragma unroll
-            for (int i = 0; i < 4; ++i) PA[(16 * w + 4 * q + i) * 200 + 16 * jt + r] = (bf16)0; }
-    }
-    __syncthreads();
-    f32x4 o[4];
-#pragma unroll
-    for (int ct = 0; ct < 4; ++ct) o[ct] = tile16(PA, 200, Vt, 200, 16 * w, 16 * ct, 192, F.lane);
+    const float* Lb = F.L + (size_t)bh * 16 * 4096 + e0;
+    f32x4 s0 = {0.f, 0.f, 0.f, 0.f}, s1 = {0.f, 0.f, 0.f, 0.f};
+    { f32x4 la[12], lb[12];
+#pragma unroll
+      for (int m = 0; m < 12; ++m) { if (m < n0) { la[m] = *(const f32x4*)(Lb + (size_t)m * 4096); lb[m] = *(const f32x4*)(Lb + (size_t)m * 4096 + 4); } else { la[m] = (f32x4){0.f, 0.f, 0.f, 0.f}; lb[m] = (f32x4){0.f, 0.f, 0.f, 0.f}; } }
+#pragma unroll
+      for (int m = 0; m < 12; ++m) { if (m < n0) { s0 = s0 * gC + la[m]; s1 = s1 * gC + lb[m]; } } }
+    size_t go = (size_t)(b * 2048 + n0 * 128 + j) * 512 + h * 64 + d0;
+    u32x4 q0 = ((const u32x4*)(F.Q + go))[0], q1 = ((const u32x4*)(F.Q + go))[1], k0 = ((const u32x4*)(F.K + go))[0], k1 = ((const u32x4*)(F.K + go))[1], v0 = ((const u32x4*)(F.V + go))[0], v1 = ((const u32x4*)(F.V + go))[1];
+    f32x4 ln0 = *(const f32x4*)(Lb + (size_t)n0 * 4096), ln1 = *(const f32x4*)(Lb + (size_t)n0 * 4096 + 4);
     float lng[4], lnb[4];
 #pragma unroll
     for (int ct = 0; ct < 4; ++ct) { lng[ct] = F.rln_g[h * 64 + 16 * ct + r]; lnb[ct] = F.rln_b[h * 64 + 16 * ct + r]; }
-#pragma unroll
-    for (int i = 0; i < 4; ++i) { const int row = row0 + 16 * w + 4 * q + i;
-        const float mean = sum16((o[0][i] + o[1][i]) + (o[2][i] + o[3][i])) * (1.f / 64);
-        const float d0 = o[0][i] - mean, d1 = o[1][i] - mean, d2 = o[2][i] - mean, d3 = o[3][i] - mean;
-        const float rstd = 1.0f / sqrtf(sum16((d0 * d0 + d1 * d1) + (d2 * d2 + d3 * d3)) * (1.f / 64) + EPS);
-        const float dd[4] = {d0, d1, d2, d3};
-#pragma unroll
-        for (int ct = 0; ct < 4; ++ct) { float y = dd[ct] * rstd * lng[ct] + lnb[ct]; y *= bf2f(F.Gt[(size_t)row * 512 + h * 64 + 16 * ct + r]); F.MIX[(size_t)row * 1024 + 512 + h * 64 + 16 * ct + r] = (bf16)f2bf(y); } }
-    __syncthreads();
+    const float fq = ex2(lg * (float)(j + 1));
+#pragma unroll 1
+    for (int ci = 0; ci < 4; ++ci) {
+        const int n = n0 + ci, row0 = b * 2048 + n * 128;
+        *(LAS u32x4*)(Qs + j * 72 + d0) = q0; *(LAS u32x4*)(Qs + j * 72 + d0 + 8) = q1; *(LAS u32x4*)(Ks + j * 72 + d0) = k0; *(LAS u32x4*)(Ks + j * 72 + d0 + 8) = k1;
+        { u32x4 a0, a1;
+#pragma unroll
+          for (int e = 0; e < 4; ++e) { a0[e] = pk2(bflo(q0[e]) * fq, bfhi(q0[e]) * fq); a1[e] = pk2(bflo(q1[e]) * fq, bfhi(q1[e]) * fq); }
+          *(LAS u32x4*)(PA + j * 200 + 128 + d0) = a0; *(LAS u32x4*)(PA + j * 200 + 128 + d0 + 8) = a1; }
+#pragma unroll
+        for (int e = 0; e < 4; ++e) {
+            Vt[(d0 + 2 * e) * 200 + j] = (bf16)(v0[e] & 0xffffu); Vt[(d0 + 2 * e + 1) * 200 + j] = (bf16)(v0[e] >> 16);
+            Vt[(d0 + 8 + 2 * e) * 200 + j] = (bf16)(v1[e] & 0xffffu); Vt[(d0 + 8 + 2 * e + 1) * 200 + j] = (bf16)(v1[e] >> 16); }
+#pragma unroll
+        for (int e = 0; e < 4; ++e) { Vt[(dv0 + e) * 200 + 128 + sd] = (bf16)f2bf(s0[e]); Vt[(dv0 + 4 + e) * 200 + 128 + sd] = (bf16)f2bf(s1[e]); }
+        s0 = s0 * gC + ln0; s1 = s1 * gC + ln1;
+        if (n == 15) { float* rp = F.out + OUT_RETP + (size_t)bh * 4096 + e0; *(f32x4*)rp = s0; *(f32x4*)(rp + 4) = s1; }
+        __syncthreads();
+        if (ci < 3) {
+            go += (size_t)128 * 512;
+            q0 = ((const u32x4*)(F.Q + go))[0]; q1 = ((const u32x4*)(F.Q + go))[1]; k0 = ((const u32x4*)(F.K + go))[0]; k1 = ((const u32x4*)(F.K + go))[1]; v0 = ((const u32x4*)(F.V + go))[0]; v1 = ((const u32x4*)(F.V + go))[1];
+            ln0 = *(const f32x4*)(Lb + (size_t)(n + 1) * 4096); ln1 = *(const f32x4*)(Lb + (size_t)(n + 1) * 4096 + 4); }
+        bf16 gv[4][4];
+#pragma unroll
+        for (int i = 0; i < 4; ++i)
+#pragma unroll
+            for (int ct = 0; ct < 4; ++ct) gv[i][ct] = F.Gt[(size_t)(row0 + 16 * w + 4 * q + i) * 512 + h * 64 + 16 * ct + r];
+        for (int jt = 0; jt < 8; ++jt) {
+            if (jt <= w) { const f32x4 acc = tile16(Qs, 72, Ks, 72, 16 * w, 16 * jt, 64, F.lane);
+#pragma unroll
+                for (int i = 0; i < 4; ++i) { const int ii = 16 * w + 4 * q + i, jj = 16 * jt + r; const float p = (ii >= jj) ? acc[i] * ex2(lg * (float)(ii - jj)) : 0.f; PA[ii * 200 + jj] = (bf16)f2bf(p); } }
+            else {
+#pragma unroll
+                for (int i = 0; i < 4; ++i) PA[(16 * w + 4 * q + i) * 200 + 16 * jt + r] = (bf16)0; }
+        }
+        __syncthreads();
+        f32x4 o[4];
+#pragma unroll
+        for (int ct = 0; ct < 4; ++ct) o[ct] = tile16(PA, 200, Vt, 200, 16 * w, 16 * ct, 192, F.lane);
+#pragma unroll
+        for (int i = 0; i < 4; ++i) { const int row = row0 + 16 * w + 4 * q + i;
+            const float mean = sum16((o[0][i] + o[1][i]) + (o[2][i] + o[3][i])) * (1.f / 64);
+            const float c0 = o[0][i] - mean, c1 = o[1][i] - mean, c2 = o[2][i] - mean, c3 = o[3][i] - mean;
+            const float rstd = 1.0f / sqrtf(sum16((c0 * c0 + c1 * c1) + (c2 * c2 + c3 * c3)) * (1.f / 64) + EPS);
+            const float dd[4] = {c0, c1, c2, c3};
+#pragma unroll
+            for (int ct = 0; ct < 4; ++ct) { float y = dd[ct] * rstd * lng[ct] + lnb[ct]; y *= bf2f(gv[i][ct]); F.MIX[(size_t)row * 1024 + 512 + h * 64 + 16 * ct + r] = (bf16)f2bf(y); } }
+        __syncthreads();
+    }
 }
 
 template <int NKS>
@@ -640,24 +698,39 @@
         *(unsigned*)(base + (size_t)r * 512 + col) = pk2(v0, v1); *(unsigned*)(base + (size_t)r * 512 + col + 128) = pk2(w0, w1); }
     __syncthreads();
 }
-template <int NKS>
+template <int NKS, bool WITHZ>
 DI void small_res_unit(const Ctx& F, int id, const bf16* A, int lda, const bf16* Bt, const float* xs, const float* gate) {
     const int ru = id & 7, cu = id >> 3;
     small_partials<NKS>(F, A, lda, MP + 64 * ru, Bt, lda, 32 * cu, 32 * cu + 16);
-    const int row = F.tid >> 3, c = (F.tid & 7) * 2, rs = 64 * ru + row, r = MP + rs; const float* gr = gate + (size_t)pg8::bidx_of_row(r) * NMOD;
+    const int row = F.tid >> 3, c = (F.tid & 7) * 2, rs = 64 * ru + row, r = MP + rs; const float* mr = F.MOD + (size_t)pg8::bidx_of_row(r) * NMOD; const float* gr = gate + (size_t)pg8::bidx_of_row(r) * NMOD;
+    float q = 0.f;
 #pragma unroll
     for (int t = 0; t < 2; ++t) { const int col = 32 * cu + 16 * t + c; const float v0 = red_sum(F, row, 16 * t + c), v1 = red_sum(F, row, 16 * t + c + 1);
-        const float x0 = xs[(size_t)rs * D + col], x1 = xs[(size_t)rs * D + col + 1];
-        F.out[(size_t)r * D + col] = x0 + gr[col] * v0; F.out[(size_t)r * D + col + 1] = x1 + gr[col + 1] * v1; }
+        const float x0 = xs[(size_t)rs * D + col] + gr[col] * v0, x1 = xs[(size_t)rs * D + col + 1] + gr[col + 1] * v1;
+        F.out[(size_t)r * D + col] = x0; F.out[(size_t)r * D + col + 1] = x1;
+        if (WITHZ) { q += x0 * x0 + x1 * x1; *(unsigned*)(F.XN + (size_t)r * D + col) = pk2(x0 * F.g_ffn[col] * (1.0f + mr[4096 + col]), x1 * F.g_ffn[col + 1] * (1.0f + mr[4096 + col + 1])); } }
+    if (WITHZ) { q += __shfl_xor(q, 1); q += __shfl_xor(q, 2); q += __shfl_xor(q, 4); if ((F.tid & 7) == 0) F.SSQS[rs * 32 + cu] = q; }
     __syncthreads();
 }
 DI void small_ff1_unit(const Ctx& F, int id) {
     const int ru = id & 7, cu = id >> 3;
     small_partials<4>(F, F.XN, D, MP + 64 * ru, F.Wt_1, D, 32 * cu, 32 * cu + 16);
-    const int row = F.tid >> 3, c = (F.tid & 7) * 2, r = MP + 64 * ru + row;
-#pragma unroll
-    for (int t = 0; t < 2; ++t) { const float v0 = fmaxf(red_sum(F, row, 16 * t + c), 0.f), v1 = fmaxf(red_sum(F, row, 16 * t + c + 1), 0.f);
-        *(unsigned*)(F.H + (size_t)r * FF + 32 * cu + 16 * t + c) = pk2(v0 * v0, v1 * v1); }
+    const int row = F.tid >> 3, c = (F.tid & 7) * 2, rs = 64 * ru + row, r = MP + rs; const float* br = F.BIAS2 + (size_t)pg8::bidx_of_row(r) * FF;
+    float tot = 0.f;
+#pragma unroll
+    for (int i = 0; i < 8; ++i) { const f32x4 s4 = *(const f32x4*)(F.SSQS + rs * 32 + 4 * i); tot += (s4[0] + s4[1]) + (s4[2] + s4[3]); }
+    const float rstd = 1.0f / sqrtf(tot * (1.f / D) + EPS);
+#pragma unroll
+    for (int t = 0; t < 2; ++t) { const int col = 32 * cu + 16 * t + c; const float v0 = fmaxf(red_sum(F, row, 16 * t + c) * rstd + br[col], 0.f), v1 = fmaxf(red_sum(F, row, 16 * t + c + 1) * rstd + br[col + 1], 0.f);
+        *(unsigned*)(F.H + (size_t)r * FF + col) = pk2(v0 * v0, v1 * v1); }
+    __syncthreads();
+}
+DI void bias2_unit(const Ctx& F, int id) {
+    const int ru = id % 3, cu = id / 3;
+    small_partials<4>(F, F.SH2B, D, 64 * ru, F.Wt_1, D, 32 * cu, 32 * cu + 16);
+    const int row = F.tid >> 3, c = (F.tid & 7) * 2;
+#pragma unroll
+    for (int t = 0; t < 2; ++t) { const int col = 32 * cu + 16 * t + c; F.BIAS2[(size_t)(64 * ru + row) * FF + col] = red_sum(F, row, 16 * t + c); F.BIAS2[(size_t)(64 * ru + row) * FF + col + 1] = red_sum(F, row, 16 * t + c + 1); }
     __syncthreads();
 }
 
@@ -737,7 +810,7 @@
     F.cln_g = a.in[12]; F.cln_b = a.in[13]; F.rln_g = a.in[14]; F.rln_b = a.in[15]; F.w_out = a.in[16]; F.g_ffn = a.in[17]; F.w_ff1 = a.in[18]; F.w_ff2 = a.in[19]; F.g_fin = a.in[20];
     F.out = a.out; unsigned char* ws = a.ws;
     F.Wt_in = (bf16*)(ws + WS_WIN); F.Wt_out = (bf16*)(ws + WS_WOUT); F.Wt_1 = (bf16*)(ws + WS_W1); F.Wt_2 = (bf16*)(ws + WS_W2); F.MOD = (float*)(ws + WS_MOD); F.cosT = (float*)(ws + WS_COS); F.sinT = (float*)(ws + WS_SIN);
-    F.XN = (bf16*)(ws + WS_XN); F.U = (bf16*)(ws + WS_U); F.Q = (bf16*)(ws + WS_Q); F.K = (bf16*)(ws + WS_K); F.V = (bf16*)(ws + WS_V); F.Gt = (bf16*)(ws + WS_G); F.MIX = (bf16*)(ws + WS_MIX); F.L = (float*)(ws + WS_L); F.H = (bf16*)(ws + WS_H);
+    F.XN = (bf16*)(ws + WS_XN); F.U = (bf16*)(ws + WS_U); F.Q = (bf16*)(ws + WS_Q); F.K = (bf16*)(ws + WS_K); F.V = (bf16*)(ws + WS_V); F.Gt = (bf16*)(ws + WS_G); F.MIX = (bf16*)(ws + WS_MIX); F.L = (float*)(ws + WS_L); F.H = (bf16*)(ws + WS_H); F.BIAS2 = (float*)(ws + WS_BIAS2); F.SSQ = (float*)(ws + WS_SSQ); F.SSQS = (float*)(ws + WS_SSQS); F.SH2B = (bf16*)(ws + WS_SH2B);
     if (F.tid < 8) ((volatile LAS unsigned*)(F.lds + 131072 + 64))[F.tid] = 0u;
     __syncthreads();
     XcdBarrier bar = xcd_barrier_post((unsigned*)ws, (volatile LAS unsigned*)(F.lds + 131072 + 64));
@@ -757,18 +830,41 @@
     if (IN(2)) REP(2) { pg8::Gemm g{F.XN, F.Wt_in, MP, DIN, D}; pg8::StaticOrder S; S.init(MP, DIN, F.G, F.bid); pg8::EpiIn E{F.U, F.Q, F.K, F.V, F.Gt, F.cosT, F.sinT};
         pg8::gemm_phase<pg8::EpiIn, pg8::StaticOrder, true, true>(F.lds, g, S, E);
         for (int id = F.bid; id < 768; id += F.G) small_in_unit(F, id); } SEAM(2);
+#if defined(PROBE_DUPG) && (PROBE_DUPG == 2)
+    xcd_barrier(bar);
+    if (IN(2)) REP(2) { pg8::Gemm g{F.XN, F.Wt_in, MP, DIN, D}; pg8::StaticOrder S; S.init(MP, DIN, F.G, F.bid); pg8::EpiIn E{F.U, F.Q, F.K, F.V, F.Gt, F.cosT, F.sinT};
+        pg8::gemm_phase<pg8::EpiIn, pg8::StaticOrder, true, true>(F.lds, g, S, E);
+        for (int id = F.bid; id < 768; id += F.G) small_in_unit(F, id); }
+    xcd_barrier(bar);
+#endif
     if (IN(3)) REP(3) { p3a_phase(F); } SEAM(3);
-    if (IN(4)) REP(4) { for (int u = F.bid; u < 1024; u += F.G) ret_out_unit(F, u); } SEAM(4);
-    if (IN(5)) REP(5) { pg8::Gemm g{F.MIX, F.Wt_out, MP, D, D}; pg8::StaticOrder S; S.init(MP, D, F.G, F.bid); pg8::EpiRes E{F.xp, F.xs, F.out, F.MOD + 2048};
-        pg8::gemm_phase<pg8::EpiRes, pg8::StaticOrder, true, true>(F.lds, g, S, E);
-        for (int id = F.bid; id < 256; id += F.G) small_res_unit<4>(F, id, F.MIX, D, F.Wt_out, F.xs, F.MOD + 2048); } SEAM(5);
-    if (IN(6)) REP(6) { modnorm_phase(F, F.out, F.out + (size_t)MP * D, F.g_ffn, 3072, 4096); } SEAM(6);
-    if (IN(7)) REP(7) { pg8::Gemm g{F.XN, F.Wt_1, MP, FF, D}; pg8::StaticOrder S; S.init(MP, FF, F.G, F.bid); pg8::EpiFF1 E{F.H};
+    if (IN(4)) REP(4) { for (int qd = F.bid; qd < 256; qd += F.G) ret_out_quad(F, qd); } SEAM(4);
+    if (IN(5)) REP(5) { pg8::Gemm g{F.MIX, F.Wt_out, MP, D, D}; pg8::StaticOrder S; S.init(MP, D, F.G, F.bid); pg8::EpiOutZ E{F.xp, F.out, F.MOD, F.g_ffn, F.XN, F.SSQ};
+        pg8::gemm_phase<pg8::EpiOutZ, pg8::StaticOrder, true, true>(F.lds, g, S, E);
+        for (int id = F.bid; id < 256; id += F.G) small_res_unit<4, true>(F, id, F.MIX, D, F.Wt_out, F.xs, F.MOD + 2048);
+        for (int id = F.bid; id < 384; id += F.G) bias2_unit(F, id); }
+    if (IN(5) && IN(7)) xcd_barrier(bar);
+#if defined(PROBE_DUPG) && (PROBE_DUPG == 5)
+    xcd_barrier(bar);
+    if (IN(5)) REP(5) { pg8::Gemm g{F.MIX, F.Wt_out, MP, D, D}; pg8::StaticOrder S; S.init(MP, D, F.G, F.bid); pg8::EpiOutZ E{F.xp, F.out, F.MOD, F.g_ffn, F.XN, F.SSQ};
+        pg8::gemm_phase<pg8::EpiOutZ, pg8::StaticOrder, true, true>(F.lds, g, S, E);
+        for (int id = F.bid; id < 256; id += F.G) small_res_unit<4, true>(F, id, F.MIX, D, F.Wt_out, F.xs, F.MOD + 2048);
+        for (int id = F.bid; id < 384; id += F.G) bias2_unit(F, id); }
+    xcd_barrier(bar);
+#endif
+    if (IN(7)) REP(7) { pg8::Gemm g{F.XN, F.Wt_1, MP, FF, D}; pg8::StaticOrder S; S.init(MP, FF, F.G, F.bid); pg8::EpiFF1 E{F.H, F.SSQ, F.BIAS2};
         pg8::gemm_phase<pg8::EpiFF1, pg8::StaticOrder, true, true>(F.lds, g, S, E);
         for (int id = F.bid; id < 1024; id += F.G) small_ff1_unit(F, id); } SEAM(7);
+#if defined(PROBE_DUPG) && (PROBE_DUPG == 7)
+    xcd_barrier(bar);
+    if (IN(7)) REP(7) { pg8::Gemm g{F.XN, F.Wt_1, MP, FF, D}; pg8::StaticOrder S; S.init(MP, FF, F.G, F.bid); pg8::EpiFF1 E{F.H, F.SSQ, F.BIAS2};
+        pg8::gemm_phase<pg8::EpiFF1, pg8::StaticOrder, true, true>(F.lds, g, S, E);
+        for (int id = F.bid; id < 1024; id += F.G) small_ff1_unit(F, id); }
+    xcd_barrier(bar);
+#endif
     if (IN(8)) REP(8) { pg8::Gemm g{F.H, F.Wt_2, MP, D, FF}; pg8::StaticOrder S; S.init(MP, D, F.G, F.bid); pg8::EpiRes E{F.out, F.out + (size_t)MP * D, F.out, F.MOD + 5120};
         pg8::gemm_phase<pg8::EpiRes, pg8::StaticOrder, true, true>(F.lds, g, S, E);
-        for (int id = F.bid; id < 256; id += F.G) small_res_unit<16>(F, id, F.H, FF, F.Wt_2, F.out + (size_t)MP * D, F.MOD + 5120); } SEAM(8);
+        for (int id = F.bid; id < 256; id += F.G) small_res_unit<16, false>(F, id, F.H, FF, F.Wt_2, F.out + (size_t)MP * D, F.MOD + 5120); } SEAM(8);
     if (IN(9)) REP(9) { final_norm_phase(F); }
 #undef IN
 #undef SEAM
```

After: 768.6 us. 1.04x faster.
